# Kernel tuning notes

Measured on AMD Instinct MI355X. Metric: run time of the kernel, lower is better.

Reference implementation:

```python
"""Two consecutive layers of a hybrid post-norm (DeepNorm) decoder trunk.

Each layer has two sub-layers:
  1. Token mixing: a single combined input projection of the normalised residual stream
     whose columns are partitioned into (a) an RWKV-7 time-mixing group (8 heads x 64,
     generalized delta-rule state with data-dependent decay and vector-valued in-context
     learning rate), (b) a DeepSeek-V3-style multi-head latent attention group (8 heads,
     low-rank q and kv latents, decoupled shared rotary key), and (c) two per-channel
     sigmoid gates (one per branch). Each branch is projected to D_MODEL, the branches are
     merged as sigmoid(g_rwkv)*y_rwkv + sigmoid(g_mla)*y_mla, then one output projection.
  2. Channel mixing: gated MLP with a causal depthwise convolution (width 3) between the
     up-projection and the SiLU gate.
Both sub-layers use x <- LayerNorm(alpha*x + f(x)), alpha = (2*DEPTH)**0.25.
16 learned meta tokens are prepended before the first layer and dropped from the output.

Inputs:  x (BATCH, SEQ, D_MODEL) float32, meta tokens (16, D_MODEL), per-layer weights
         stacked along a leading DEPTH axis.
Output:  (BATCH, SEQ, D_MODEL)
"""
import jax, jax.numpy as jnp
from jax import lax
import numpy as np

D_MODEL = 1024
BATCH = 16
SEQ = 4096
DEPTH = 2

N_META = 16

HEAD_DIM = 64
RWKV_HEADS = 8
RWKV_WIDTH = RWKV_HEADS * HEAD_DIM
DECAY_LORA = 64
ICLR_LORA = 64
GATE_LORA = 160
GN_EPS = 64e-5

MLA_HEADS = 8
QK_NOPE_DIM = 64
QK_ROPE_DIM = 32
V_HEAD_DIM = 64
Q_LORA_RANK = 256
KV_LORA_RANK = 256
ROPE_THETA = 10000.0
ATTN_BLOCK = 128
MLA_WIDTH = MLA_HEADS * V_HEAD_DIM

D_FF = 2816
CONV_WIDTH = 3

N_BRANCHES = 2
RWKV_COLS = 3 * RWKV_WIDTH + DECAY_LORA + ICLR_LORA + GATE_LORA
MLA_COLS = Q_LORA_RANK + KV_LORA_RANK + QK_ROPE_DIM
GATE_COLS = N_BRANCHES * D_MODEL
IN_COLS = RWKV_COLS + MLA_COLS + GATE_COLS

DEEPNORM_ALPHA = float((2 * DEPTH) ** 0.25)
DEEPNORM_BETA = float((8 * DEPTH) ** -0.25)
LN_EPS = 1e-5
RMS_EPS = 1e-6


def _layer_norm(x, g, b):
    xf = x.astype(jnp.float32)
    mu = jnp.mean(xf, axis=-1, keepdims=True)
    var = jnp.mean(jnp.square(xf - mu), axis=-1, keepdims=True)
    return ((xf - mu) * lax.rsqrt(var + LN_EPS) * g + b).astype(x.dtype)


def _rms_norm(x, g):
    xf = x.astype(jnp.float32)
    return (xf * lax.rsqrt(jnp.mean(jnp.square(xf), axis=-1, keepdims=True) + RMS_EPS) * g).astype(x.dtype)


def _shift(x, n):
    return jnp.pad(x, ((0, 0), (n, 0), (0, 0)))[:, : x.shape[1]]


def _rope(x, pos):
    half = x.shape[-1] // 2
    inv_freq = ROPE_THETA ** (-jnp.arange(half, dtype=jnp.float32) / half)
    ang = pos.astype(jnp.float32)[:, None] * inv_freq[None, :]
    cos = jnp.cos(ang)[None, :, None, :]
    sin = jnp.sin(ang)[None, :, None, :]
    x1 = x[..., :half].astype(jnp.float32)
    x2 = x[..., half:].astype(jnp.float32)
    return jnp.concatenate([x1 * cos - x2 * sin, x1 * sin + x2 * cos], axis=-1).astype(x.dtype)


def _wkv7_scan(r, decay, k, v, kk, a):
    B, T, H, N = r.shape

    def step(S, inp):
        r_t, w_t, k_t, v_t, kk_t, a_t = inp
        s_kk = jnp.einsum('bhvk,bhk->bhv', S, kk_t)
        S = (S * w_t[:, :, None, :]
             - s_kk[..., :, None] * (kk_t * a_t)[:, :, None, :]
             + v_t[..., :, None] * k_t[:, :, None, :])
        y_t = jnp.einsum('bhvk,bhk->bhv', S, r_t)
        return S, y_t

    xs = tuple(jnp.moveaxis(t, 1, 0) for t in (r, decay, k, v, kk, a))
    S0 = jnp.zeros((B, H, N, N), dtype=r.dtype)
    _, y = lax.scan(step, S0, xs)
    return jnp.moveaxis(y, 0, 1)


def _rwkv7_mix(p, mu, w0, w_lora_up, a0, a_lora_up, g_lora_up, k_k, k_a, r_k, lnx_g, lnx_b):
    B, T, _ = p.shape
    p = p + (_shift(p, 1) - p) * mu
    splits = np.cumsum([RWKV_WIDTH, RWKV_WIDTH, RWKV_WIDTH, DECAY_LORA, ICLR_LORA]).tolist()
    r, k, v, wd, ad, gd = jnp.split(p, splits, axis=-1)
    w_raw = -jax.nn.softplus(-(w0 + jnp.tanh(wd) @ w_lora_up)) - 0.5
    decay = jnp.exp(-jnp.exp(w_raw.astype(jnp.float32))).astype(p.dtype)
    a = jax.nn.sigmoid(a0 + ad @ a_lora_up)
    g = jax.nn.sigmoid(gd) @ g_lora_up

    def heads(t):
        return t.reshape(B, T, RWKV_HEADS, HEAD_DIM)

    kk = heads(k * k_k).astype(jnp.float32)
    kk = (kk / jnp.maximum(jnp.sqrt(jnp.sum(kk * kk, axis=-1, keepdims=True)), 1e-12)).astype(p.dtype)
    k = k * (1.0 + (a - 1.0) * k_a)
    r_h, k_h, v_h, a_h, w_h = heads(r), heads(k), heads(v), heads(a), heads(decay)
    y = _wkv7_scan(r_h, w_h, k_h, v_h, kk, a_h)
    yf = y.astype(jnp.float32)
    ym = jnp.mean(yf, axis=-1, keepdims=True)
    yv = jnp.mean(jnp.square(yf - ym), axis=-1, keepdims=True)
    yn = ((yf - ym) * lax.rsqrt(yv + GN_EPS)).reshape(B, T, RWKV_WIDTH) * lnx_g + lnx_b
    yn = yn.astype(p.dtype)
    bonus = (jnp.sum(r_h * k_h * r_k, axis=-1, keepdims=True) * v_h).reshape(B, T, RWKV_WIDTH)
    return (yn + bonus) * g


def _causal_attention(q, k, v):
    T = q.shape[1]
    scale = 1.0 / float(np.sqrt(q.shape[-1]))
    bounds = [(0, N_META)] + [(s, min(s + ATTN_BLOCK, T)) for s in range(N_META, T, ATTN_BLOCK)]
    outs = []
    for s, e in bounds:
        sc = jnp.einsum('bqhd,bkhd->bhqk', q[:, s:e], k[:, :e],
                        preferred_element_type=jnp.float32) * scale
        causal = jnp.arange(e)[None, :] <= jnp.arange(s, e)[:, None]
        sc = jnp.where(causal[None, None], sc, -jnp.inf)
        probs = jax.nn.softmax(sc, axis=-1).astype(v.dtype)
        outs.append(jnp.einsum('bhqk,bkhd->bqhd', probs, v[:, :e]))
    return jnp.concatenate(outs, axis=1)


def _mla(p, pos, q_norm_g, w_uq, kv_norm_g, w_uk, w_uv):
    B, T, _ = p.shape
    cq, ckv, kr = jnp.split(p, [Q_LORA_RANK, Q_LORA_RANK + KV_LORA_RANK], axis=-1)
    q = (_rms_norm(cq, q_norm_g) @ w_uq).reshape(B, T, MLA_HEADS, QK_NOPE_DIM + QK_ROPE_DIM)
    q = jnp.concatenate([q[..., :QK_NOPE_DIM], _rope(q[..., QK_NOPE_DIM:], pos)], axis=-1)
    ckv = _rms_norm(ckv, kv_norm_g)
    k_nope = (ckv @ w_uk).reshape(B, T, MLA_HEADS, QK_NOPE_DIM)
    v = (ckv @ w_uv).reshape(B, T, MLA_HEADS, V_HEAD_DIM)
    k_rope = _rope(kr[:, :, None, :], pos)
    k = jnp.concatenate([k_nope, jnp.broadcast_to(k_rope, (B, T, MLA_HEADS, QK_ROPE_DIM))], axis=-1)
    return _causal_attention(q, k, v).reshape(B, T, MLA_WIDTH)


def _conv_ffn(x, w_up, conv_w, conv_b, w_down):
    u = x @ w_up
    u = sum(conv_w[CONV_WIDTH - 1 - j] * _shift(u, j) for j in range(CONV_WIDTH)) + conv_b
    gate, val = jnp.split(u, 2, axis=-1)
    return (jax.nn.silu(gate) * val) @ w_down


def setup_inputs(seed: int = 0) -> dict:
    key = jax.random.key(seed)
    ks = iter(list(jax.random.split(key, 48)))
    L = DEPTH
    beta = DEEPNORM_BETA

    def nrm(shape, scale):
        return scale * jax.random.normal(next(ks), shape, jnp.float32)

    def gain(shape):
        return 1.0 + nrm(shape, 0.02)

    def unif(shape, lo, hi):
        return jax.random.uniform(next(ks), shape, jnp.float32, lo, hi)

    return {
        'x': nrm((BATCH, SEQ, D_MODEL), 1.0),
        'meta_tokens': nrm((N_META, D_MODEL), 1.0),
        'ln_in_g': gain((D_MODEL,)),
        'ln_in_b': nrm((D_MODEL,), 0.02),
        'w_in': nrm((L, D_MODEL, IN_COLS), D_MODEL ** -0.5),
        'mu_shift': unif((L, RWKV_COLS), 0.0, 1.0),
        'w0': unif((L, RWKV_WIDTH), -5.0, 1.0),
        'w_lora_up': nrm((L, DECAY_LORA, RWKV_WIDTH), 0.1),
        'a0': nrm((L, RWKV_WIDTH), 0.5),
        'a_lora_up': nrm((L, ICLR_LORA, RWKV_WIDTH), 0.1),
        'g_lora_up': nrm((L, GATE_LORA, RWKV_WIDTH), GATE_LORA ** -0.5),
        'k_k': 0.85 + nrm((L, RWKV_WIDTH), 0.02),
        'k_a': gain((L, RWKV_WIDTH)),
        'r_k': nrm((L, RWKV_HEADS, HEAD_DIM), 0.1),
        'lnx_g': gain((L, RWKV_WIDTH)),
        'lnx_b': nrm((L, RWKV_WIDTH), 0.02),
        'q_norm_g': gain((L, Q_LORA_RANK)),
        'w_uq': nrm((L, Q_LORA_RANK, MLA_HEADS * (QK_NOPE_DIM + QK_ROPE_DIM)), Q_LORA_RANK ** -0.5),
        'kv_norm_g': gain((L, KV_LORA_RANK)),
        'w_uk': nrm((L, KV_LORA_RANK, MLA_HEADS * QK_NOPE_DIM), KV_LORA_RANK ** -0.5),
        'w_uv': nrm((L, KV_LORA_RANK, MLA_HEADS * V_HEAD_DIM), KV_LORA_RANK ** -0.5),
        'w_proj_rwkv': nrm((L, RWKV_WIDTH, D_MODEL), beta * RWKV_WIDTH ** -0.5),
        'w_proj_mla': nrm((L, MLA_WIDTH, D_MODEL), beta * MLA_WIDTH ** -0.5),
        'w_out': nrm((L, D_MODEL, D_MODEL), beta * D_MODEL ** -0.5),
        'ln1_g': gain((L, D_MODEL)),
        'ln1_b': nrm((L, D_MODEL), 0.02),
        'w_up': nrm((L, D_MODEL, 2 * D_FF), D_MODEL ** -0.5),
        'conv_w': nrm((L, CONV_WIDTH, 2 * D_FF), CONV_WIDTH ** -0.5),
        'conv_b': nrm((L, 2 * D_FF), 0.02),
        'w_down': nrm((L, D_FF, D_MODEL), beta * D_FF ** -0.5),
        'ln2_g': gain((L, D_MODEL)),
        'ln2_b': nrm((L, D_MODEL), 0.02),
    }


def reference(x, meta_tokens, ln_in_g, ln_in_b, w_in, mu_shift, w0, w_lora_up, a0, a_lora_up,
              g_lora_up, k_k, k_a, r_k, lnx_g, lnx_b, q_norm_g, w_uq, kv_norm_g, w_uk, w_uv,
              w_proj_rwkv, w_proj_mla, w_out, ln1_g, ln1_b, w_up, conv_w, conv_b, w_down,
              ln2_g, ln2_b):
    B = x.shape[0]
    meta = jnp.broadcast_to(meta_tokens[None].astype(x.dtype), (B, N_META, D_MODEL))
    h = jnp.concatenate([meta, x], axis=1)
    T = h.shape[1]
    pos = jnp.arange(T, dtype=jnp.int32)
    h = _layer_norm(h, ln_in_g, ln_in_b)
    for l in range(DEPTH):
        p = h @ w_in[l]
        p_rwkv, p_mla, p_gate = jnp.split(p, [RWKV_COLS, RWKV_COLS + MLA_COLS], axis=-1)
        y_rwkv = _rwkv7_mix(p_rwkv, mu_shift[l], w0[l], w_lora_up[l], a0[l], a_lora_up[l],
                            g_lora_up[l], k_k[l], k_a[l], r_k[l], lnx_g[l], lnx_b[l])
        y_mla = _mla(p_mla, pos, q_norm_g[l], w_uq[l], kv_norm_g[l], w_uk[l], w_uv[l])
        gate_rwkv, gate_mla = jnp.split(jax.nn.sigmoid(p_gate), N_BRANCHES, axis=-1)
        mixed = gate_rwkv * (y_rwkv @ w_proj_rwkv[l]) + gate_mla * (y_mla @ w_proj_mla[l])
        h = _layer_norm(DEEPNORM_ALPHA * h + mixed @ w_out[l], ln1_g[l], ln1_b[l])
        f = _conv_ffn(h, w_up[l], conv_w[l], conv_b[l], w_down[l])
        h = _layer_norm(DEEPNORM_ALPHA * h + f, ln2_g[l], ln2_b[l])
    return h[:, N_META:]
```

## Files before the change

### kernel.hip

```cpp
#include <hip/hip_runtime.h>
#include <hip/hip_cooperative_groups.h>
#include <cstdio>
#include <cstring>
namespace cg = cooperative_groups;

#ifndef PHMASK
#define PHMASK 0xFFFF
#endif
#ifndef PROBE_FI
#define PROBE_FI 0
#endif
#ifndef REPMASK
#define REPMASK 0
#endif
typedef unsigned short u16;
using bf16x8 = __attribute__((ext_vector_type(8))) short;
using f32x4 = __attribute__((ext_vector_type(4))) float;

constexpr int B_ = 16, SEQ_ = 4096, NMETA_ = 16, T_ = 4112, M_ = B_ * T_, D_ = 1024;
constexpr int PC_ = 2368;
constexpr int PMLA_ = 1824, PKV_ = 2080, PKR_ = 2336;
constexpr int DFF_ = 2816;
constexpr float ALPHA_ = 1.4142135623730951f;

constexpr size_t OFF_H = 0;
constexpr size_t OFF_P = OFF_H + (size_t)M_ * 1024 * 4;
constexpr size_t OFF_DEC = OFF_P + (size_t)M_ * PC_ * 2;
constexpr size_t OFF_AA = OFF_DEC + (size_t)M_ * 512 * 4;
constexpr size_t OFF_GG = OFF_AA + (size_t)M_ * 512 * 2;
constexpr size_t OFF_Q = OFF_GG + (size_t)M_ * 512 * 2;
constexpr size_t OFF_W = OFF_Q + (size_t)M_ * 768 * 2;
constexpr size_t W_IN = 0;
constexpr size_t W_G = W_IN + (size_t)2432 * 1024;
constexpr size_t W_LW = W_G + (size_t)2048 * 1024;
constexpr size_t W_LA = W_LW + (size_t)512 * 64;
constexpr size_t W_LG = W_LA + (size_t)512 * 64;
constexpr size_t W_UQ = W_LG + (size_t)512 * 192;
constexpr size_t W_UK = W_UQ + (size_t)768 * 256;
constexpr size_t W_UV = W_UK + (size_t)512 * 256;
constexpr size_t W_PR = W_UV + (size_t)512 * 256;
constexpr size_t W_PM = W_PR + (size_t)1024 * 512;
constexpr size_t W_OUT = W_PM + (size_t)1024 * 512;
constexpr size_t W_UP = W_OUT + (size_t)1024 * 1024;
constexpr size_t W_DN = W_UP + (size_t)5632 * 1024;
constexpr size_t W_LAYER = W_DN + (size_t)1024 * 2816;
constexpr size_t OFF_ROPE = OFF_W + 2 * W_LAYER * 2;
constexpr size_t OFF_CTR = OFF_ROPE + (size_t)T_ * 16 * 8;
constexpr size_t OFF_ZERO = OFF_CTR + 256;
constexpr size_t OFF_BAR = OFF_ZERO + 8192;
constexpr size_t OFF_HB2 = OFF_BAR + 16384;
constexpr size_t WS_TOTAL = OFF_HB2 + (size_t)512 * 1024 * 2;
constexpr int HB_SPLIT = 65280;

struct Job { const float* src; u16* dst; int ld, c0, K, Kpad, Nv, Np, mode, tile0; };
struct Params {
  const float* in[32];
  float* out;
  char* ws;
  Job jobs[26];
  int nconv;
  int pad0;
};

__constant__ double ROPE_C[16] = {0.15915494309189535, 0.08949940160889101, 0.050329212104487035, 0.0283021958306234,
                                  0.015915494309189534, 0.008949940160889102, 0.005032921210448704, 0.00283021958306234,
                                  0.0015915494309189536, 0.0008949940160889102, 0.0005032921210448703, 0.00028302195830623395,
                                  0.00015915494309189535, 8.949940160889102e-05, 5.0329212104487035e-05, 2.8302195830623396e-05};

__device__ __forceinline__ int launder(int x) { asm volatile("" : "+v"(x)); return x; }
typedef __bf16 bf16x2_t __attribute__((ext_vector_type(2)));
typedef float f32x2_t __attribute__((ext_vector_type(2)));
__device__ __forceinline__ unsigned pk2(float a, float b) {
  f32x2_t v = {a, b};
  bf16x2_t r = __builtin_convertvector(v, bf16x2_t);
  return *(unsigned*)&r;
}
__device__ __forceinline__ u16 f2bf(float f) { return (u16)(pk2(f, 0.f) & 0xffffu); }
__device__ __forceinline__ float bf2f(unsigned h) { return __uint_as_float(h << 16); }
__device__ __forceinline__ float bflo(unsigned w) { return __uint_as_float(w << 16); }
__device__ __forceinline__ float bfhi(unsigned w) { return __uint_as_float(w & 0xffff0000u); }
__device__ __forceinline__ float sigmoidf_(float x) { return 1.0f / (1.0f + __expf(-x)); }

__device__ __forceinline__ int fresh_lane() { int x; asm volatile("v_mbcnt_lo_u32_b32 %0, -1, 0\n\tv_mbcnt_hi_u32_b32 %0, -1, %0" : "=v"(x)); return x; }
#define PHASE_TID const int tid = wave0 * 64 + fresh_lane(); const int lane = tid & 63, wave = tid >> 6; (void)lane; (void)wave;
template <int CTRL>
__device__ __forceinline__ float dppf(float x) {
  return __int_as_float(__builtin_amdgcn_update_dpp(0, __float_as_int(x), CTRL, 0xF, 0xF, true));
}
__device__ __forceinline__ float sum8(float x) {
  x += dppf<0xB1>(x);
  x += dppf<0x4E>(x);
  x += dppf<0x141>(x);
  return x;
}
__device__ __forceinline__ float sum16(float x) {
  x = sum8(x);
  x += dppf<0x140>(x);
  return x;
}
__device__ __forceinline__ float shx(float x, int lane, int o) {
  return __int_as_float(__builtin_amdgcn_ds_bpermute((lane ^ o) << 2, __float_as_int(x)));
}
__device__ __forceinline__ float wave_sum(float x, int lane) {
  x = sum16(x);
  x += shx(x, lane, 16);
  x += shx(x, lane, 32);
  return x;
}

constexpr int BM = 128, BN = 128, BK = 64, LDT = 64;
constexpr int SMEM_BYTES = 73728;

template <int MODE>
struct AL {
  const void* base;
  int ld;
  int row0;
  int t0;
  int kvalid;
  const float* mu;
  int fn;
  struct Raw { uint4 x, y; };
  __device__ __forceinline__ Raw fetch(int r, int k) const {
    Raw w;
    { unsigned z = (MODE == 3) ? (unsigned)launder(0) : 0u; w.x = make_uint4(z, z, z, z); w.y = w.x; }
    if (MODE == 0) {
      const float* p = (const float*)base + (size_t)(row0 + r) * ld + k;
      w.x = *(const uint4*)p;
      w.y = *(const uint4*)(p + 4);
    } else if (MODE == 1) {
      const u16* p = (const u16*)base + (size_t)(row0 + r) * ld + k;
      w.x = *(const uint4*)p;
    } else if (MODE == 4) {
      const float* p = (const float*)base + (size_t)(row0 + r) * ld + k;
      float4 a = *(const float4*)p, b = *(const float4*)(p + 4);
      w.x = make_uint4(pk2(a.x, a.y), pk2(a.z, a.w), pk2(b.x, b.y), pk2(b.z, b.w));
    } else if (MODE == 2) {
      int t = t0 + r;
      if (t >= 0 && t < T_) {
        const float* p = (const float*)base + (size_t)(row0 + t) * ld + k;
        w.x = *(const uint4*)p;
        w.y = *(const uint4*)(p + 4);
      }
    } else {
      int row = row0 + r;
      int t = row % T_;
      if (k < kvalid) {
        const u16* p = (const u16*)base + (size_t)row * ld + k;
        w.x = *(const uint4*)p;
        if (t > 0) w.y = *(const uint4*)(p - ld);
      }
    }
    return w;
  }
  __device__ __forceinline__ uint4 cvt(const Raw& w, int k) const {
    if (MODE == 0 || MODE == 2) {
      uint4 o;
      o.x = pk2(__uint_as_float(w.x.x), __uint_as_float(w.x.y));
      o.y = pk2(__uint_as_float(w.x.z), __uint_as_float(w.x.w));
      o.z = pk2(__uint_as_float(w.y.x), __uint_as_float(w.y.y));
      o.w = pk2(__uint_as_float(w.y.z), __uint_as_float(w.y.w));
      return o;
    } else if (MODE == 1 || MODE == 4) {
      return w.x;
    } else {
      if (k >= kvalid) { unsigned z = (unsigned)launder(0); return make_uint4(z, z, z, z); }
      unsigned cw[4] = {w.x.x, w.x.y, w.x.z, w.x.w};
      unsigned pw[4] = {w.y.x, w.y.y, w.y.z, w.y.w};
      unsigned ow[4];
#pragma unroll
      for (int e = 0; e < 4; e++) {
        float x0 = bflo(cw[e]), x1 = bfhi(cw[e]);
        float p0 = bflo(pw[e]), p1 = bfhi(pw[e]);
        float v0 = x0 + (p0 - x0) * mu[k + 2 * e];
        float v1 = x1 + (p1 - x1) * mu[k + 2 * e + 1];
        if (fn == 0) {
          v0 = 1.0f - 2.0f / (__expf(2.0f * v0) + 1.0f);
          v1 = 1.0f - 2.0f / (__expf(2.0f * v1) + 1.0f);
        } else if (fn == 2) {
          v0 = sigmoidf_(v0);
          v1 = sigmoidf_(v1);
        }
        ow[e] = pk2(v0, v1);
      }
      return make_uint4(ow[0], ow[1], ow[2], ow[3]);
    }
  }
};

template <int NI>
__device__ __forceinline__ void zero_acc(f32x4 (&acc)[4][NI]) {
#pragma unroll
  for (int i = 0; i < 4; i++)
#pragma unroll
    for (int j = 0; j < NI; j++) acc[i][j] = f32x4{0.f, 0.f, 0.f, 0.f};
}

#define REP4(X) X(0) X(1) X(2) X(3)
template <class ALT, int NI>
__device__ __forceinline__ void gemm_loop(f32x4 (&acc)[4][NI], const ALT& al, const u16* __restrict__ Bt, int ldb, int n0,
                                          int K, char* smem, const int tid) {
  const int lane = tid & 63, wave = tid >> 6;
  const int wr = wave >> 1, wc = wave & 1, fr = lane & 15, fq = lane >> 4;
  const int lr = tid >> 3, lk = (tid & 7) * 8, lsw = ((tid & 7) ^ (lr & 7)) * 8;
  u16* sa = (u16*)smem;
  u16* sb = sa + 2 * BM * LDT;
  typename ALT::Raw ra0, ra1, ra2, ra3;
  uint4 rb0 = make_uint4(0,0,0,0), rb1 = rb0, rb2 = rb0, rb3 = rb0;
  const u16* bp = Bt + (size_t)(n0 + lr) * ldb + lk;
#define GL_FETCH(i) ra##i = al.fetch(lr + 32 * i, kf); if (i < NI) rb##i = *(const uint4*)(bp + (size_t)(32 * i) * ldb + kb);
#define GL_STORE(i) *(uint4*)(a_ + (lr + 32 * i) * LDT + lsw) = al.cvt(ra##i, kt * BK + lk); if (i < NI) *(uint4*)(b_ + (lr + 32 * i) * LDT + lsw) = rb##i;
  {
    const int kf = lk, kb = 0;
    REP4(GL_FETCH)
  }
  const int nk = K / BK;
  for (int kt = 0; kt < nk; kt++) {
    u16* a_ = sa + (kt & 1) * BM * LDT;
    u16* b_ = sb + (kt & 1) * BN * LDT;
    REP4(GL_STORE)
    __syncthreads();
    if (kt + 1 < nk) {
      const int kf = (kt + 1) * BK + lk, kb = (kt + 1) * BK;
      REP4(GL_FETCH)
    }
#pragma unroll
    for (int ks = 0; ks < 2; ks++) {
      bf16x8 af[4], bf[NI];
#pragma unroll
      for (int i = 0; i < 4; i++) af[i] = *(const bf16x8*)(a_ + (wr * 64 + i * 16 + fr) * LDT + (((ks * 4 + fq) ^ (fr & 7)) * 8));
#pragma unroll
      for (int i = 0; i < NI; i++) bf[i] = *(const bf16x8*)(b_ + (wc * (NI * 16) + i * 16 + fr) * LDT + (((ks * 4 + fq) ^ (fr & 7)) * 8));
#pragma unroll
      for (int mi = 0; mi < 4; mi++)
#pragma unroll
        for (int ni = 0; ni < NI; ni++)
          acc[mi][ni] = __builtin_amdgcn_mfma_f32_16x16x32_bf16(af[mi], bf[ni], acc[mi][ni], 0, 0, 0);
    }
  }
  __syncthreads();
#undef GL_FETCH
#undef GL_STORE
}


struct ADma { const u16* base; int ld; int row0; int t0; const u16* zero; int mode; const char* wsb; };
constexpr int G3_STAGE = 12288;

template <int NI>
__device__ __forceinline__ void gemm3(f32x4 (&acc)[8][NI], const ADma& a, const u16* __restrict__ Bt, int ldb, int n0, int K,
                                      char* smem, const int tid) {
  const int lane = tid & 63, wave = tid >> 6;
  const int wr = wave >> 1, wc = wave & 1, fr = lane & 15, fq = lane >> 4;
  const int kc8 = ((lane & 3) ^ ((4 - (lane >> 4)) & 3)) * 8;
  const int psw = (fq ^ ((4 - (fr >> 2)) & 3)) * 8;
  u16* sm = (u16*)smem;
  const u16* ap0 = nullptr;
  unsigned ao0 = 0, ao1 = 0, ao2 = 0, ao3 = 0;
  if (a.mode == 0) {
    ap0 = a.base + (size_t)(a.row0 + wave * 64 + (lane >> 2)) * a.ld + kc8;
  } else {
    const unsigned bo = (unsigned)((const char*)a.base - a.wsb), zo = (unsigned)((const char*)a.zero - a.wsb) + kc8 * 2;
#define G3_AP(j)                                                                          \
    {                                                                                     \
      int t = a.t0 + wave * 64 + j * 16 + (lane >> 2);                                    \
      ao##j = (t >= 0 && t < T_) ? bo + (unsigned)(((a.row0 + t) * a.ld + kc8) * 2) : zo; \
    }
    REP4(G3_AP)
#undef G3_AP
  }
  const u16* bp0 = Bt + (size_t)(n0 + wave * (8 * NI) + (lane >> 2)) * ldb + kc8;
  const size_t astep = (size_t)16 * a.ld;
  const size_t bstep = (size_t)16 * ldb;
#define G3_ISSUE(j)                                                                                                              \
  __builtin_amdgcn_global_load_lds((a.mode == 0) ? (const unsigned*)(ap0 + j * astep + kof) : (const unsigned*)(a.wsb + ao##j + kof * 2), (unsigned*)(st_ + (wave * 64 + j * 16) * 32 + lane * 8), 16, 0, 0); \
  if (2 * j < NI) __builtin_amdgcn_global_load_lds((const unsigned*)(bp0 + j * bstep + kof), (unsigned*)(st_ + 8192 + (wave * (8 * NI) + j * 16) * 32 + lane * 8), 16, 0, 0);
  const int nk = K / 32;
  asm volatile("s_waitcnt vmcnt(0)" ::: "memory");
  {
    const int kof = 0;
    u16* st_ = sm;
    REP4(G3_ISSUE)
  }
  if (nk > 1) {
    const int kof = 32;
    u16* st_ = sm + G3_STAGE;
    REP4(G3_ISSUE)
  }
  int cur = 0, nxt = 2;
  const unsigned lds0 = (unsigned)(size_t)(__attribute__((address_space(3))) char*)smem;
  const unsigned aoff = lds0 + (unsigned)(((wr * 128 + fr) * 32 + psw) * 2);
  const unsigned boff = lds0 + 16384u + (unsigned)(((wc * (NI * 16) + fr) * 32 + psw) * 2);
#define G3_DSR(dst, addr, off) asm volatile("ds_read_b128 %0, %1 offset:" #off : "=v"(dst) : "v"(addr))
  for (int kt = 0; kt < nk; kt++) {
    if (kt + 1 < nk) {
      if (NI == 4) asm volatile("s_waitcnt vmcnt(6)" ::: "memory");
      else asm volatile("s_waitcnt vmcnt(5)" ::: "memory");
    } else {
      asm volatile("s_waitcnt vmcnt(0)" ::: "memory");
    }
    __builtin_amdgcn_s_barrier();
    if (kt + 2 < nk) {
      const int kof = (kt + 2) * 32;
      u16* st_ = sm + nxt * G3_STAGE;
      REP4(G3_ISSUE)
    }
    const unsigned aaddr = aoff + (unsigned)cur * (G3_STAGE * 2);
    const unsigned baddr = boff + (unsigned)cur * (G3_STAGE * 2);
    bf16x8 af[8], bf[NI];
    G3_DSR(af[0], aaddr, 0); G3_DSR(af[1], aaddr, 1024); G3_DSR(af[2], aaddr, 2048); G3_DSR(af[3], aaddr, 3072);
    G3_DSR(af[4], aaddr, 4096); G3_DSR(af[5], aaddr, 5120); G3_DSR(af[6], aaddr, 6144); G3_DSR(af[7], aaddr, 7168);
    G3_DSR(bf[0], baddr, 0); G3_DSR(bf[1], baddr, 1024);
    if (NI == 4) {
      G3_DSR(bf[NI - 2], baddr, 2048); G3_DSR(bf[NI - 1], baddr, 3072);
      asm volatile("s_waitcnt lgkmcnt(0)"
                   : "+v"(af[0]), "+v"(af[1]), "+v"(af[2]), "+v"(af[3]), "+v"(af[4]), "+v"(af[5]), "+v"(af[6]), "+v"(af[7]),
                     "+v"(bf[0]), "+v"(bf[1]), "+v"(bf[NI - 2]), "+v"(bf[NI - 1]));
    } else {
      asm volatile("s_waitcnt lgkmcnt(0)"
                   : "+v"(af[0]), "+v"(af[1]), "+v"(af[2]), "+v"(af[3]), "+v"(af[4]), "+v"(af[5]), "+v"(af[6]), "+v"(af[7]),
                     "+v"(bf[0]), "+v"(bf[1]));
    }
#pragma unroll
    for (int mi = 0; mi < 8; mi++)
#pragma unroll
      for (int ni = 0; ni < NI; ni++)
        acc[mi][ni] = __builtin_amdgcn_mfma_f32_16x16x32_bf16(af[mi], bf[ni], acc[mi][ni], 0, 0, 0);
    cur = (cur == 2) ? 0 : cur + 1;
    nxt = (nxt == 2) ? 0 : nxt + 1;
  }
  asm volatile("s_waitcnt lgkmcnt(0)" ::: "memory");
  __syncthreads();
#undef G3_DSR
#undef G3_ISSUE
}

template <int NI>
__device__ __forceinline__ void zero_acc8(f32x4 (&acc)[8][NI]) {
#pragma unroll
  for (int i = 0; i < 8; i++)
#pragma unroll
    for (int j = 0; j < NI; j++) acc[i][j] = f32x4{0.f, 0.f, 0.f, 0.f};
}


__device__ __forceinline__ bool map_tile(int i, int nblk, int MT, int NT, int& mt, int& nt) {
  const int locs = nblk >> 3;
  const int xcd = blockIdx.x & 7, loc = blockIdx.x >> 3;
  const int q = (i * 8 + xcd) * locs + loc;
  if (q >= MT * NT) return false;
  const int nfull = NT >> 3, per = MT * 8;
  if (q < nfull * per) {
    int pp = q / per, r = q - pp * per;
    mt = r >> 3;
    nt = pp * 8 + (r & 7);
  } else {
    int r = q - nfull * per;
    int w = NT - nfull * 8;
    mt = r / w;
    nt = nfull * 8 + (r - mt * w);
  }
  return true;
}

#define ACC_COORDS const int wr = wave >> 1, wc = wave & 1, fr = lane & 15, fq = lane >> 4;

__device__ __forceinline__ void conv_tile(const Params& p, int t, char* smem, const int tid) {
  int j = 0;
#pragma unroll 1
  for (int i = 1; i < 26; i++)
    if (t >= p.jobs[i].tile0) j = i;
  const Job& jb = p.jobs[j];
  float(*tile)[33] = (float(*)[33])smem;
  int local = t - jb.tile0;
  int nkt = jb.Kpad >> 5;
  int kt = local % nkt, nt = local / nkt;
  int tx = tid & 31, ty = tid >> 5;
  int n = nt * 32 + tx;
  int col;
  if (jb.mode == 0) col = jb.c0 + n;
  else { int jn = n >> 7, i = n & 127; col = (i < 64) ? (64 * jn + i) : (DFF_ + 64 * jn + (i - 64)); }
#pragma unroll
  for (int i = 0; i < 4; i++) {
    int k = kt * 32 + ty + 8 * i;
    float v = 0.f;
    if (k < jb.K && n < jb.Nv) v = jb.src[(size_t)k * jb.ld + col];
    tile[ty + 8 * i][tx] = v;
  }
  __syncthreads();
#pragma unroll
  for (int i = 0; i < 4; i++) {
    int nn = nt * 32 + ty + 8 * i;
    int k = kt * 32 + tx;
    jb.dst[(size_t)nn * jb.Kpad + k] = f2bf(tile[tx][ty + 8 * i]);
  }
  __syncthreads();
}

__device__ __forceinline__ void ln_row(const float* __restrict__ src, const float* __restrict__ g,
                                       const float* __restrict__ b, float* __restrict__ dst, int lane, u16* __restrict__ dstb = nullptr) {
  float4 v[4];
  float s = 0.f;
#pragma unroll
  for (int i = 0; i < 4; i++) {
    v[i] = *(const float4*)(src + i * 256 + lane * 4);
    s += v[i].x + v[i].y + v[i].z + v[i].w;
  }
  float mean = wave_sum(s, lane) * (1.0f / 1024.0f);
  float q = 0.f;
#pragma unroll
  for (int i = 0; i < 4; i++) {
    float a = v[i].x - mean, b2 = v[i].y - mean, c = v[i].z - mean, d = v[i].w - mean;
    q += a * a + b2 * b2 + c * c + d * d;
  }
  float rstd = rsqrtf(wave_sum(q, lane) * (1.0f / 1024.0f) + 1e-5f);
#pragma unroll
  for (int i = 0; i < 4; i++) {
    float4 gg = *(const float4*)(g + i * 256 + lane * 4);
    float4 bb = *(const float4*)(b + i * 256 + lane * 4);
    float4 o;
    o.x = (v[i].x - mean) * rstd * gg.x + bb.x;
    o.y = (v[i].y - mean) * rstd * gg.y + bb.y;
    o.z = (v[i].z - mean) * rstd * gg.z + bb.z;
    o.w = (v[i].w - mean) * rstd * gg.w + bb.w;
    *(float4*)(dst + i * 256 + lane * 4) = o;
    if (dstb) *(uint2*)(dstb + i * 256 + lane * 4) = make_uint2(pk2(o.x, o.y), pk2(o.z, o.w));
  }
}

struct ScanIn {
  float kk[16][64], wr[16][64], w[16][64], kt[16][64], kka[16][64], v[16][64], g[16][64];
  float c[16][4];
};
struct ScanRaw { uint2 r, k, v, rp, kp, vp, a, g; float4 dec; };

__device__ __forceinline__ ScanRaw scan_fetch(const u16* __restrict__ P, const float* __restrict__ DEC,
                                              const u16* __restrict__ AA, const u16* __restrict__ GG, int rowbase, int t,
                                              int hc) {
  ScanRaw w;
  size_t row = (size_t)(rowbase + t);
  const u16* pp = P + row * PC_ + hc;
  w.r = *(const uint2*)(pp);
  w.k = *(const uint2*)(pp + 512);
  w.v = *(const uint2*)(pp + 1024);
  if (t > 0) {
    w.rp = *(const uint2*)(pp - PC_);
    w.kp = *(const uint2*)(pp - PC_ + 512);
    w.vp = *(const uint2*)(pp - PC_ + 1024);
  } else {
    w.rp = make_uint2(0, 0); w.kp = make_uint2(0, 0); w.vp = make_uint2(0, 0);
  }
  w.dec = *(const float4*)(DEC + row * 512 + hc);
  w.a = *(const uint2*)(AA + row * 512 + hc);
  w.g = *(const uint2*)(GG + row * 512 + hc);
  return w;
}

__device__ __forceinline__ void unpack4(uint2 u, float (&o)[4]) {
  o[0] = bflo(u.x); o[1] = bfhi(u.x); o[2] = bflo(u.y); o[3] = bfhi(u.y);
}

__device__ __forceinline__ void scan_unit(const Params& p, int l, int bh, char* smem, const int tid) {
  const int lane = tid & 63, wave = tid >> 6;
  const int b = bh >> 3, h = bh & 7;
  const int rowbase = b * T_;
  const u16* P = (const u16*)(p.ws + OFF_P);
  const float* DEC = (const float*)(p.ws + OFF_DEC);
  const u16* AA = (const u16*)(p.ws + OFF_AA);
  const u16* GG = (const u16*)(p.ws + OFF_GG);
  u16* YR = (u16*)(p.ws + OFF_AA);
  ScanIn* in = (ScanIn*)smem;
  float(*ybuf)[64] = (float(*)[64])(smem + 2 * sizeof(ScanIn));
  const int tl = tid >> 4, kq = tid & 15, hc = h * 64 + kq * 4;
  float mu_r[4], mu_k[4], mu_v[4], kkw[4], kaw[4], omk[4], rkw[4], lg[4], lb[4];
  {
    const float* mu = p.in[5] + (size_t)l * 1824;
#pragma unroll
    for (int e = 0; e < 4; e++) {
      mu_r[e] = mu[hc + e];
      mu_k[e] = mu[512 + hc + e];
      mu_v[e] = mu[1024 + hc + e];
      kkw[e] = p.in[11][l * 512 + hc + e];
      kaw[e] = p.in[12][l * 512 + hc + e];
      omk[e] = 1.0f - kaw[e];
      rkw[e] = p.in[13][l * 512 + hc + e];
      lg[e] = p.in[14][l * 512 + hc + e];
      lb[e] = p.in[15][l * 512 + hc + e];
    }
  }
  const int rp = lane >> 3, ks = lane & 7, row0 = wave * 16 + rp * 2;
  float S[2][8];
#pragma unroll
  for (int i = 0; i < 2; i++)
#pragma unroll
    for (int e = 0; e < 8; e++) S[i][e] = 0.f;

  auto stage = [&](const ScanRaw& w, ScanIn& dst) {
    float r[4], k[4], v[4], rq[4], kp[4], vp[4], a[4], g[4];
    unpack4(w.r, r); unpack4(w.k, k); unpack4(w.v, v);
    unpack4(w.rp, rq); unpack4(w.kp, kp); unpack4(w.vp, vp);
    unpack4(w.a, a); unpack4(w.g, g);
    float dec[4] = {w.dec.x, w.dec.y, w.dec.z, w.dec.w};
    float kkr[4], ss = 0.f;
#pragma unroll
    for (int e = 0; e < 4; e++) {
      r[e] = r[e] + (rq[e] - r[e]) * mu_r[e];
      k[e] = k[e] + (kp[e] - k[e]) * mu_k[e];
      v[e] = v[e] + (vp[e] - v[e]) * mu_v[e];
      kkr[e] = k[e] * kkw[e];
      ss += kkr[e] * kkr[e];
    }
    ss = sum16(ss);
    float inv = 1.0f / fmaxf(sqrtf(ss), 1e-12f);
    float c1 = 0.f, c2 = 0.f, c3 = 0.f;
    float kk[4], ktl[4], kka[4], wr[4];
#pragma unroll
    for (int e = 0; e < 4; e++) {
      kk[e] = kkr[e] * inv;
      ktl[e] = k[e] * fmaf(a[e], kaw[e], omk[e]);
      kka[e] = kk[e] * a[e];
      wr[e] = dec[e] * r[e];
      c1 += kka[e] * r[e];
      c2 += ktl[e] * r[e];
      c3 += r[e] * ktl[e] * rkw[e];
    }
    c1 = sum16(c1); c2 = sum16(c2); c3 = sum16(c3);
    *(float4*)&dst.kk[tl][kq * 4] = make_float4(kk[0], kk[1], kk[2], kk[3]);
    *(float4*)&dst.wr[tl][kq * 4] = make_float4(wr[0], wr[1], wr[2], wr[3]);
    *(float4*)&dst.w[tl][kq * 4] = make_float4(dec[0], dec[1], dec[2], dec[3]);
    *(float4*)&dst.kt[tl][kq * 4] = make_float4(ktl[0], ktl[1], ktl[2], ktl[3]);
    *(float4*)&dst.kka[tl][kq * 4] = make_float4(kka[0], kka[1], kka[2], kka[3]);
    *(float4*)&dst.v[tl][kq * 4] = make_float4(v[0], v[1], v[2], v[3]);
    *(float4*)&dst.g[tl][kq * 4] = make_float4(g[0], g[1], g[2], g[3]);
    if (kq == 0) *(float4*)&dst.c[tl][0] = make_float4(c1, c2, c3, 0.f);
  };

  {
    ScanRaw w0 = scan_fetch(P, DEC, AA, GG, rowbase, tl, hc);
    stage(w0, in[0]);
  }
  __syncthreads();
  constexpr int NCH = T_ / 16;
  for (int c = 0; c < NCH; c++) {
    ScanIn& cur = in[c & 1];
    ScanRaw nx;
    const bool have_next = (c + 1 < NCH);
    if (have_next) nx = scan_fetch(P, DEC, AA, GG, rowbase, (c + 1) * 16 + tl, hc);
#pragma unroll 2
    for (int s = 0; s < 16; s++) {
      float kk[8], wr[8], w[8], kt[8], kka[8];
      *(float4*)&kk[0] = *(const float4*)&cur.kk[s][ks * 8];
      *(float4*)&kk[4] = *(const float4*)&cur.kk[s][ks * 8 + 4];
      *(float4*)&wr[0] = *(const float4*)&cur.wr[s][ks * 8];
      *(float4*)&wr[4] = *(const float4*)&cur.wr[s][ks * 8 + 4];
      *(float4*)&w[0] = *(const float4*)&cur.w[s][ks * 8];
      *(float4*)&w[4] = *(const float4*)&cur.w[s][ks * 8 + 4];
      *(float4*)&kt[0] = *(const float4*)&cur.kt[s][ks * 8];
      *(float4*)&kt[4] = *(const float4*)&cur.kt[s][ks * 8 + 4];
      *(float4*)&kka[0] = *(const float4*)&cur.kka[s][ks * 8];
      *(float4*)&kka[4] = *(const float4*)&cur.kka[s][ks * 8 + 4];
      float2 vv = *(const float2*)&cur.v[s][row0];
      float2 cc = *(const float2*)&cur.c[s][0];
      float vr[2] = {vv.x, vv.y};
      float d1[2], d2[2];
#pragma unroll
      for (int i = 0; i < 2; i++) {
        float a0 = 0.f, a1 = 0.f, b0 = 0.f, b1 = 0.f;
#pragma unroll
        for (int e = 0; e < 8; e += 2) {
          a0 = fmaf(S[i][e], kk[e], a0);
          a1 = fmaf(S[i][e + 1], kk[e + 1], a1);
          b0 = fmaf(S[i][e], wr[e], b0);
          b1 = fmaf(S[i][e + 1], wr[e + 1], b1);
        }
        d1[i] = sum8(a0 + a1);
        d2[i] = sum8(b0 + b1);
      }
#pragma unroll
      for (int i = 0; i < 2; i++) {
        float skk = d1[i];
        float y = d2[i] - skk * cc.x + vr[i] * cc.y;
        if (ks == 0) ybuf[s][row0 + i] = y;
#pragma unroll
        for (int e = 0; e < 8; e++) S[i][e] = fmaf(S[i][e], w[e], fmaf(-skk, kka[e], vr[i] * kt[e]));
      }
    }
    __syncthreads();
    {
      float4 y4 = *(const float4*)&ybuf[tl][kq * 4];
      float y[4] = {y4.x, y4.y, y4.z, y4.w};
      float mean = sum16(y[0] + y[1] + y[2] + y[3]) * (1.0f / 64.0f);
      float q = 0.f;
#pragma unroll
      for (int e = 0; e < 4; e++) { y[e] -= mean; q += y[e] * y[e]; }
      float rstd = rsqrtf(sum16(q) * (1.0f / 64.0f) + 64e-5f);
      float c3 = cur.c[tl][2];
      float4 v4 = *(const float4*)&cur.v[tl][kq * 4];
      float4 g4 = *(const float4*)&cur.g[tl][kq * 4];
      float vv[4] = {v4.x, v4.y, v4.z, v4.w};
      float gg[4] = {g4.x, g4.y, g4.z, g4.w};
      float o[4];
#pragma unroll
      for (int e = 0; e < 4; e++) o[e] = (y[e] * rstd * lg[e] + lb[e] + c3 * vv[e]) * gg[e];
      size_t row = (size_t)(rowbase + c * 16 + tl);
      *(uint2*)(YR + row * 512 + hc) = make_uint2(pk2(o[0], o[1]), pk2(o[2], o[3]));
    }
    if (have_next) stage(nx, in[(c + 1) & 1]);
    __syncthreads();
  }
}

constexpr int KLD = 104, VLD = 72;
struct AttnSmem { u16 k[2][64 * KLD]; u16 v[2][64 * VLD]; };

__device__ __forceinline__ void attn_unit(const Params& p, int bh, int qi, char* smem, const int tid) {
  const int lane = tid & 63, wave = tid >> 6;
  const int fr = lane & 15, fq = lane >> 4;
  const int b = bh >> 3, h = bh & 7;
  const int rowbase = b * T_;
  u16* P = (u16*)(p.ws + OFF_P);
  const u16* Q = (const u16*)(p.ws + OFF_Q);
  const u16* KN = (const u16*)p.out;
  const u16* VT = (const u16*)p.out + (size_t)M_ * 512;
  const float2* ROPE = (const float2*)(p.ws + OFF_ROPE);
  AttnSmem* sm = (AttnSmem*)smem;
  const int qs = (qi == 0) ? 0 : 16 + (qi - 1) * 128;
  const int qn = (qi == 0) ? 16 : 128;
  const int q0 = qs + wave * 32;
  const bool wave_valid = (wave * 32 < qn);
  const int nkt = (qs + qn - 1) / 64 + 1;

  bf16x8 qf[2][3];
#pragma unroll
  for (int qb = 0; qb < 2; qb++) {
    int query = min(q0 + qb * 16 + fr, T_ - 1);
    const u16* qp = Q + (size_t)(rowbase + query) * 768 + h * 96;
    uint4 a0 = *(const uint4*)(qp + fq * 8);
    uint4 a1 = *(const uint4*)(qp + 32 + fq * 8);
    uint4 own = *(const uint4*)(qp + 64 + fq * 8);
    uint4 oth = *(const uint4*)(qp + 64 + (fq ^ 2) * 8);
    unsigned ow[4] = {own.x, own.y, own.z, own.w};
    unsigned tw[4] = {oth.x, oth.y, oth.z, oth.w};
    unsigned rw[4];
    const float2* rp = ROPE + (size_t)query * 16 + (fq & 1) * 8;
#pragma unroll
    for (int e = 0; e < 4; e++) {
      float2 cs0 = rp[2 * e], cs1 = rp[2 * e + 1];
      float o0 = bflo(ow[e]), o1 = bfhi(ow[e]);
      float t0 = bflo(tw[e]), t1 = bfhi(tw[e]);
      float r0, r1;
      if (fq < 2) { r0 = o0 * cs0.x - t0 * cs0.y; r1 = o1 * cs1.x - t1 * cs1.y; }
      else { r0 = t0 * cs0.y + o0 * cs0.x; r1 = t1 * cs1.y + o1 * cs1.x; }
      rw[e] = pk2(r0, r1);
    }
    uint4 a2 = make_uint4(rw[0], rw[1], rw[2], rw[3]);
    qf[qb][0] = *(bf16x8*)&a0;
    qf[qb][1] = *(bf16x8*)&a1;
    qf[qb][2] = *(bf16x8*)&a2;
  }

  f32x4 O[4][2];
#pragma unroll
  for (int i = 0; i < 4; i++)
#pragma unroll
    for (int j = 0; j < 2; j++) O[i][j] = f32x4{0.f, 0.f, 0.f, 0.f};
  float mrun[2] = {-1e30f, -1e30f}, lrun[2] = {0.f, 0.f};
  const float sc = 1.4426950408889634f / 9.797958971132712f;

  uint4 rk[3], rv[2];
  auto fetch_tile = [&](int kt) {
#pragma unroll
    for (int i = 0; i < 3; i++) {
      int c = tid + 256 * i;
      int key = c / 12, cc = c % 12;
      int t = kt * 64 + key;
      uint4 val = make_uint4(0, 0, 0, 0);
      if (t < T_) {
        size_t row = (size_t)(rowbase + t);
        if (cc < 8) val = *(const uint4*)(KN + row * 512 + h * 64 + cc * 8);
        else val = *(const uint4*)(P + row * PC_ + PKR_ + (cc - 8) * 8);
      }
      rk[i] = val;
    }
#pragma unroll
    for (int i = 0; i < 2; i++) {
      int c = tid + 256 * i;
      int dv = c >> 3, cc = c & 7;
      int t = kt * 64 + cc * 8;
      uint4 val = make_uint4(0, 0, 0, 0);
      if (t < T_) val = *(const uint4*)(VT + ((size_t)bh * 64 + dv) * T_ + t);
      rv[i] = val;
    }
  };
  auto store_tile = [&](int buf) {
#pragma unroll
    for (int i = 0; i < 3; i++) {
      int c = tid + 256 * i;
      int key = c / 12, cc = c % 12;
      *(uint4*)(&sm->k[buf][key * KLD + cc * 8]) = rk[i];
    }
#pragma unroll
    for (int i = 0; i < 2; i++) {
      int c = tid + 256 * i;
      int dv = c >> 3, cc = c & 7;
      *(uint4*)(&sm->v[buf][dv * VLD + cc * 8]) = rv[i];
    }
  };

  fetch_tile(0);
  for (int kt = 0; kt < nkt; kt++) {
    const int buf = kt & 1;
    store_tile(buf);
    __syncthreads();
    if (kt + 1 < nkt) fetch_tile(kt + 1);
    if (wave_valid && kt * 64 <= q0 + 31) {
      const u16* Ks = sm->k[buf];
      const u16* Vs = sm->v[buf];
      f32x4 s[4][2];
#pragma unroll
      for (int i = 0; i < 4; i++)
#pragma unroll
        for (int j = 0; j < 2; j++) s[i][j] = f32x4{0.f, 0.f, 0.f, 0.f};
#pragma unroll
      for (int ks = 0; ks < 3; ks++)
#pragma unroll
        for (int kb = 0; kb < 4; kb++) {
          bf16x8 kf = *(const bf16x8*)(Ks + (kb * 16 + fr) * KLD + ks * 32 + fq * 8);
#pragma unroll
          for (int qb = 0; qb < 2; qb++) s[kb][qb] = __builtin_amdgcn_mfma_f32_16x16x32_bf16(kf, qf[qb][ks], s[kb][qb], 0, 0, 0);
        }
      const bool need_mask = (kt * 64 + 63 > q0);
      unsigned pfw[2][2][4];
#pragma unroll
      for (int qb = 0; qb < 2; qb++) {
        const int query = q0 + qb * 16 + fr;
        float mx = -1e30f;
#pragma unroll
        for (int kb = 0; kb < 4; kb++)
#pragma unroll
          for (int j = 0; j < 4; j++) {
            float v = s[kb][qb][j] * sc;
            if (need_mask) {
              int key = kt * 64 + kb * 16 + fq * 4 + j;
              if (key > query) v = -1e30f;
            }
            s[kb][qb][j] = v;
            mx = fmaxf(mx, v);
          }
        mx = fmaxf(mx, shx(mx, lane, 16));
        mx = fmaxf(mx, shx(mx, lane, 32));
        float mnew = fmaxf(mrun[qb], mx);
        float alpha = exp2f(mrun[qb] - mnew);
        mrun[qb] = mnew;
        float ps = 0.f;
#pragma unroll
        for (int kb = 0; kb < 4; kb++) {
          float p0 = exp2f(s[kb][qb][0] - mnew), p1 = exp2f(s[kb][qb][1] - mnew);
          float p2 = exp2f(s[kb][qb][2] - mnew), p3 = exp2f(s[kb][qb][3] - mnew);
          ps += (p0 + p1) + (p2 + p3);
          pfw[qb][kb >> 1][(kb & 1) * 2 + 0] = pk2(p0, p1);
          pfw[qb][kb >> 1][(kb & 1) * 2 + 1] = pk2(p2, p3);
        }
        lrun[qb] = lrun[qb] * alpha + ps;
#pragma unroll
        for (int dvb = 0; dvb < 4; dvb++) {
          O[dvb][qb][0] *= alpha; O[dvb][qb][1] *= alpha; O[dvb][qb][2] *= alpha; O[dvb][qb][3] *= alpha;
        }
      }
#pragma unroll
      for (int s2 = 0; s2 < 2; s2++)
#pragma unroll
        for (int dvb = 0; dvb < 4; dvb++) {
          const u16* vp = Vs + (dvb * 16 + fr) * VLD + s2 * 32 + fq * 4;
          uint2 v0 = *(const uint2*)vp;
          uint2 v1 = *(const uint2*)(vp + 16);
          uint4 vv = make_uint4(v0.x, v0.y, v1.x, v1.y);
          bf16x8 vf = *(bf16x8*)&vv;
#pragma unroll
          for (int qb = 0; qb < 2; qb++) {
            uint4 pw = make_uint4(pfw[qb][s2][0], pfw[qb][s2][1], pfw[qb][s2][2], pfw[qb][s2][3]);
            O[dvb][qb] = __builtin_amdgcn_mfma_f32_16x16x32_bf16(vf, *(bf16x8*)&pw, O[dvb][qb], 0, 0, 0);
          }
        }
    }
  }
  __syncthreads();
  if (wave_valid) {
#pragma unroll
    for (int qb = 0; qb < 2; qb++) {
      float l = lrun[qb];
      l += shx(l, lane, 16);
      l += shx(l, lane, 32);
      float inv = 1.0f / l;
      int query = q0 + qb * 16 + fr;
      if (query < qs + qn) {
        u16* op = P + (size_t)(rowbase + query) * PC_ + PMLA_ + h * 64 + fq * 4;
#pragma unroll
        for (int dvb = 0; dvb < 4; dvb++) {
          *(uint2*)(op + dvb * 16) =
              make_uint2(pk2(O[dvb][qb][0] * inv, O[dvb][qb][1] * inv), pk2(O[dvb][qb][2] * inv, O[dvb][qb][3] * inv));
        }
      }
    }
  }
}

#define XB_TMO      128
#define XB_XCNT(j)  (256  + 64 * (j))
#define XB_XSUB(j)  (1280 + 64 * (j))
#define XB_XGEN(j)  (2304 + 64 * (j))
#define XB_TOP      3328
#define XB_TOPGEN   3392
#define XCD_BAR_WORDS 3456
#define XB_SPIN_CAP (1u << 18)
#define LAS __attribute__((address_space(3)))

__device__ __forceinline__ unsigned xb_ld(unsigned* p)              { return __hip_atomic_load(p, __ATOMIC_RELAXED, __HIP_MEMORY_SCOPE_AGENT); }
__device__ __forceinline__ unsigned xb_add(unsigned* p, unsigned v) { return __hip_atomic_fetch_add(p, v, __ATOMIC_RELAXED, __HIP_MEMORY_SCOPE_AGENT); }
__device__ __forceinline__ unsigned xb_xcc_id() { return (unsigned)__builtin_amdgcn_s_getreg((3 << 11) | 20) & 0xFu; }
#define XB_SPIN(cond, bar) do { unsigned _sp = 0; while (cond) { __builtin_amdgcn_s_sleep(1); \
    if ((++_sp & 255u) == 0u) { if (xb_ld(&(bar)[XB_TMO])) break; if (_sp > XB_SPIN_CAP) { atomicAdd(&(bar)[XB_TMO], 1u); break; } } } } while (0)

struct XcdBarrier {
    unsigned* bar; unsigned x;
    volatile LAS unsigned* st;
};

__device__ __forceinline__ XcdBarrier xcd_barrier_post(unsigned* bar, volatile LAS unsigned* st) {
    XcdBarrier b; b.bar = bar; b.x = xb_xcc_id(); b.st = st;
    if (threadIdx.x == 0) (void)xb_add(&bar[XB_XCNT(b.x)], 1u);
    return b;
}
__device__ __forceinline__ void xcd_barrier_complete(unsigned* bar, unsigned x, unsigned& nloc, unsigned& nx) {
    const unsigned G = gridDim.x * gridDim.y * gridDim.z;
    unsigned sum, cnt, mine, sp = 0u;
    for (;;) {
        sum = 0u; cnt = 0u; mine = 0u;
#pragma unroll
        for (unsigned j = 0; j < 16; ++j) { const unsigned c = xb_ld(&bar[XB_XCNT(j)]); sum += c; cnt += (c > 0u) ? 1u : 0u; mine = (j == x) ? c : mine; }
        if (sum == G) break;
        __builtin_amdgcn_s_sleep(1);
        if ((++sp & 255u) == 0u) { if (xb_ld(&bar[XB_TMO])) break; if (sp > XB_SPIN_CAP) { atomicAdd(&bar[XB_TMO], 1u); break; } }
    }
    nloc = mine > 0u ? mine : 1u; nx = cnt > 0u ? cnt : 1u;
}

__device__ __forceinline__ void xcd_barrier(const XcdBarrier& b, const int tid_) {
    asm volatile("s_waitcnt vmcnt(0)" ::: "memory");
    __syncthreads();
    if (tid_ == 0) {
        unsigned* bar = b.bar;
        __builtin_amdgcn_s_waitcnt(0);
        unsigned nloc = b.st[0], nx = b.st[1];
        if (nloc == 0u) { xcd_barrier_complete(bar, b.x, nloc, nx); b.st[0] = nloc; b.st[1] = nx; }
        const unsigned old = xb_add(&bar[XB_XSUB(b.x)], 1u);
        const unsigned gen = old / nloc;
        if (old + 1u == (gen + 1u) * nloc) {
            __builtin_amdgcn_fence(__ATOMIC_RELEASE, "agent");
            asm volatile("s_waitcnt vmcnt(0)" ::: "memory");
            const unsigned og = xb_add(&bar[XB_TOP], 1u);
            const unsigned tg = og / nx;
            if (og + 1u == (tg + 1u) * nx) xb_add(&bar[XB_TOPGEN], 1u);
            else XB_SPIN(xb_ld(&bar[XB_TOPGEN]) == tg, bar);
            __builtin_amdgcn_fence(__ATOMIC_ACQUIRE, "agent");
            xb_add(&bar[XB_XGEN(b.x)], 1u);
            asm volatile("s_waitcnt vmcnt(0)" ::: "memory");
        } else {
            XB_SPIN(xb_ld(&bar[XB_XGEN(b.x)]) == gen, bar);
            __builtin_amdgcn_fence(__ATOMIC_ACQUIRE, "agent");
            asm volatile("s_waitcnt vmcnt(0)" ::: "memory");
        }
    }
    __syncthreads();
}


__global__ void __launch_bounds__(256, 2) mega(Params p) {
  cg::grid_group grid = cg::this_grid();
  __shared__ __attribute__((aligned(16))) char smem[SMEM_BYTES];
  __shared__ int s_unit;
  __shared__ uint4 xb_words;
  if (threadIdx.x == 0) xb_words = make_uint4(0u, 0u, 0u, 0u);
  __syncthreads();
  (void)xcd_barrier_post((unsigned*)(p.ws + OFF_BAR), (volatile LAS unsigned*)&xb_words);
#define XB_SYNC() do { XcdBarrier xb_; xb_.bar = (unsigned*)(p.ws + OFF_BAR); xb_.x = xb_xcc_id(); xb_.st = (volatile LAS unsigned*)&xb_words; xcd_barrier(xb_, wave0 * 64 + fresh_lane()); } while (0)
  int wave0 = __builtin_amdgcn_readfirstlane((int)(threadIdx.x >> 6));
  asm volatile("" : "+s"(wave0));
  const int nblk = gridDim.x;
  float* H = (float*)(p.ws + OFF_H);
  u16* P = (u16*)(p.ws + OFF_P);
  float* DEC = (float*)(p.ws + OFF_DEC);
  u16* AA = (u16*)(p.ws + OFF_AA);
  u16* GG = (u16*)(p.ws + OFF_GG);
  u16* Q = (u16*)(p.ws + OFF_Q);
  u16* MIX = (u16*)(p.ws + OFF_DEC);
  u16* HB1 = (u16*)p.out + (size_t)2 * M_ * 512;
  u16* HB2 = (u16*)(p.ws + OFF_HB2);
  u16* HBH = (u16*)(p.ws + OFF_AA);
  const u16* ZERO = (const u16*)(p.ws + OFF_ZERO);
  u16* ACT = (u16*)(p.ws + OFF_P);
  float2* ROPE = (float2*)(p.ws + OFF_ROPE);
  int* CTR = (int*)(p.ws + OFF_CTR);
  u16* KN = (u16*)p.out;
  u16* VT = KN + (size_t)M_ * 512;
  u16* YR = AA;

  {
  PHASE_TID
  for (int t = blockIdx.x; t < p.nconv; t += nblk) conv_tile(p, t, smem, tid);
  for (int i = blockIdx.x * 256 + tid; i < T_ * 16; i += nblk * 256) {
    int t = i >> 4, f = i & 15;
    double rev = (double)t * ROPE_C[f];
    rev -= floor(rev);
    float r = (float)rev;
    ROPE[i] = make_float2(__builtin_amdgcn_cosf(r), __builtin_amdgcn_sinf(r));
  }
  for (int row = blockIdx.x * 4 + wave; row < M_; row += nblk * 4) {
    int b = row / T_, t = row % T_;
    const float* src = (t < NMETA_) ? (p.in[1] + (size_t)t * 1024) : (p.in[0] + ((size_t)b * SEQ_ + (t - NMETA_)) * 1024);
    ln_row(src, p.in[2], p.in[3], H + (size_t)row * 1024, lane, (row < HB_SPLIT) ? HB1 + (size_t)row * 1024 : HB2 + (size_t)(row - HB_SPLIT) * 1024);
  }
  if (blockIdx.x == 0 && tid < 16) CTR[tid] = 0;
  if (blockIdx.x == 1) { for (int i = tid; i < 2048; i += 256) ((unsigned*)(p.ws + OFF_ZERO))[i] = 0u; }
  }
  grid.sync();

#pragma unroll 1
  for (int ph_ = 0; ph_ < 20; ph_++) {
    const int l = ph_ / 10, kph = ph_ - l * 10;
    const u16* WL = (const u16*)(p.ws + OFF_W) + (size_t)l * W_LAYER;
    if (kph == 0) {
    PHASE_TID
    for (int it_ = 0; it_ * nblk < 257 * 19; it_++) {
      int mt, nt;
      if (!map_tile(it_, nblk, 257, 19, mt, nt)) continue;
      f32x4 acc[8][4];
      zero_acc8(acc);
      ADma al = ADma{(mt < 255) ? HB1 : HB2, 1024, (mt < 255) ? mt * 256 : mt * 256 - HB_SPLIT, 0, ZERO, 0};
      gemm3(acc, al, WL + W_IN, 1024, nt * 128, 1024, smem, tid);
      ACC_COORDS
#pragma unroll
      for (int mi = 0; mi < 8; mi++)
#pragma unroll
        for (int ni = 0; ni < 4; ni++) {
          int col = nt * 128 + wc * 64 + ni * 16 + fr;
          if (col < PC_) {
#pragma unroll
            for (int j = 0; j < 4; j++) {
              int row = mt * 256 + wr * 128 + mi * 16 + fq * 4 + j;
              P[(size_t)row * PC_ + col] = f2bf(acc[mi][ni][j]);
            }
          }
        }
    }
    }
    if (kph == 1) {
    PHASE_TID
    {
      const float* qg = p.in[16] + l * 256;
      const float* kvg = p.in[18] + l * 256;
      for (int row = blockIdx.x * 4 + wave; row < M_; row += nblk * 4) {
        u16* pr = P + (size_t)row * PC_;
        uint2 cq = *(const uint2*)(pr + PMLA_ + lane * 4);
        uint2 ckv = *(const uint2*)(pr + PKV_ + lane * 4);
        float a[4], c[4];
        unpack4(cq, a);
        unpack4(ckv, c);
        float s1 = a[0] * a[0] + a[1] * a[1] + a[2] * a[2] + a[3] * a[3];
        float s2 = c[0] * c[0] + c[1] * c[1] + c[2] * c[2] + c[3] * c[3];
        s1 = wave_sum(s1, lane);
        s2 = wave_sum(s2, lane);
        float r1 = rsqrtf(s1 * (1.0f / 256.0f) + 1e-6f), r2 = rsqrtf(s2 * (1.0f / 256.0f) + 1e-6f);
        float4 g1 = *(const float4*)(qg + lane * 4), g2 = *(const float4*)(kvg + lane * 4);
        *(uint2*)(pr + PMLA_ + lane * 4) = make_uint2(pk2(a[0] * r1 * g1.x, a[1] * r1 * g1.y), pk2(a[2] * r1 * g1.z, a[3] * r1 * g1.w));
        *(uint2*)(pr + PKV_ + lane * 4) = make_uint2(pk2(c[0] * r2 * g2.x, c[1] * r2 * g2.y), pk2(c[2] * r2 * g2.z, c[3] * r2 * g2.w));
        if (lane < 16) {
          int t = row % T_;
          float x1 = bf2f(pr[PKR_ + lane]), x2 = bf2f(pr[PKR_ + 16 + lane]);
          float2 cs = ROPE[t * 16 + lane];
          pr[PKR_ + lane] = f2bf(x1 * cs.x - x2 * cs.y);
          pr[PKR_ + 16 + lane] = f2bf(x1 * cs.y + x2 * cs.x);
        }
      }
      const float* mu = p.in[5] + (size_t)l * 1824;
      for (int tile = blockIdx.x; tile < 514 * 12; tile += nblk) {
        int mt = tile / 12, sub = tile % 12, which = sub >> 2, nt = sub & 3;
        f32x4 acc[4][4];
        zero_acc(acc);
        ACC_COORDS
        if (which == 0) {
          AL<3> al{P + 1536, PC_, mt * 128, 0, 64, mu + 1536, 0};
          gemm_loop(acc, al, WL + W_LW, 64, nt * 128, 64, smem, tid);
          const float* w0 = p.in[6] + l * 512;
#pragma unroll
          for (int mi = 0; mi < 4; mi++)
#pragma unroll
            for (int ni = 0; ni < 4; ni++) {
              int col = nt * 128 + wc * 64 + ni * 16 + fr;
              float w0c = w0[col];
#pragma unroll
              for (int j = 0; j < 4; j++) {
                int row = mt * 128 + wr * 64 + mi * 16 + fq * 4 + j;
                float x = -(acc[mi][ni][j] + w0c);
                float sp = fmaxf(x, 0.f) + log1pf(__expf(-fabsf(x)));
                float wraw = -sp - 0.5f;
                DEC[(size_t)row * 512 + col] = __expf(-__expf(wraw));
              }
            }
        } else if (which == 1) {
          AL<3> al{P + 1600, PC_, mt * 128, 0, 64, mu + 1600, 1};
          gemm_loop(acc, al, WL + W_LA, 64, nt * 128, 64, smem, tid);
          const float* a0 = p.in[8] + l * 512;
#pragma unroll
          for (int mi = 0; mi < 4; mi++)
#pragma unroll
            for (int ni = 0; ni < 4; ni++) {
              int col = nt * 128 + wc * 64 + ni * 16 + fr;
              float a0c = a0[col];
#pragma unroll
              for (int j = 0; j < 4; j++) {
                int row = mt * 128 + wr * 64 + mi * 16 + fq * 4 + j;
                AA[(size_t)row * 512 + col] = f2bf(sigmoidf_(acc[mi][ni][j] + a0c));
              }
            }
        } else {
          AL<3> al{P + 1664, PC_, mt * 128, 0, 160, mu + 1664, 2};
          gemm_loop(acc, al, WL + W_LG, 192, nt * 128, 192, smem, tid);
#pragma unroll
          for (int mi = 0; mi < 4; mi++)
#pragma unroll
            for (int ni = 0; ni < 4; ni++) {
              int col = nt * 128 + wc * 64 + ni * 16 + fr;
#pragma unroll
              for (int j = 0; j < 4; j++) {
                int row = mt * 128 + wr * 64 + mi * 16 + fq * 4 + j;
                GG[(size_t)row * 512 + col] = f2bf(acc[mi][ni][j]);
              }
            }
        }
      }
    }
    }
    if (kph == 2) {
    PHASE_TID
    for (int it_ = 0; it_ * nblk < 257 * 14; it_++) {
      int mt, sub;
      if (!map_tile(it_, nblk, 257, 14, mt, sub)) continue;
      f32x4 acc[8][4];
      zero_acc8(acc);
      ACC_COORDS
      if (sub < 6) {
        ADma al{P + PMLA_, PC_, mt * 256, 0, ZERO, 0};
        gemm3(acc, al, WL + W_UQ, 256, sub * 128, 256, smem, tid);
#pragma unroll
        for (int mi = 0; mi < 8; mi++)
#pragma unroll
          for (int ni = 0; ni < 4; ni++) {
            int col = sub * 128 + wc * 64 + ni * 16 + fr;
#pragma unroll
            for (int j = 0; j < 4; j++) {
              int row = mt * 256 + wr * 128 + mi * 16 + fq * 4 + j;
              Q[(size_t)row * 768 + col] = f2bf(acc[mi][ni][j]);
            }
          }
      } else if (sub < 10) {
        int nt = sub - 6;
        ADma al{P + PKV_, PC_, mt * 256, 0, ZERO, 0};
        gemm3(acc, al, WL + W_UK, 256, nt * 128, 256, smem, tid);
#pragma unroll
        for (int mi = 0; mi < 8; mi++)
#pragma unroll
          for (int ni = 0; ni < 4; ni++) {
            int col = nt * 128 + wc * 64 + ni * 16 + fr;
#pragma unroll
            for (int j = 0; j < 4; j++) {
              int row = mt * 256 + wr * 128 + mi * 16 + fq * 4 + j;
              KN[(size_t)row * 512 + col] = f2bf(acc[mi][ni][j]);
            }
          }
      } else {
        int nt = sub - 10;
        ADma al{P + PKV_, PC_, mt * 256, 0, ZERO, 0};
        gemm3(acc, al, WL + W_UV, 256, nt * 128, 256, smem, tid);
#pragma unroll
        for (int mi = 0; mi < 8; mi++)
#pragma unroll
          for (int ni = 0; ni < 4; ni++) {
            int col = nt * 128 + wc * 64 + ni * 16 + fr;
            int row = mt * 256 + wr * 128 + mi * 16 + fq * 4;
            int b = row / T_, t = row % T_;
            size_t o = ((size_t)(b * 512 + col)) * T_ + t;
            *(uint2*)(VT + o) = make_uint2(pk2(acc[mi][ni][0], acc[mi][ni][1]), pk2(acc[mi][ni][2], acc[mi][ni][3]));
          }
      }
    }
    }
    if (kph == 3) {
    PHASE_TID
    {
      const int xcd = blockIdx.x & 7;
      const int total = 16 + 16 * 33;
      while (true) {
        if (tid == 0) s_unit = atomicAdd(&CTR[l * 8 + xcd], 1);
        __syncthreads();
        int u = s_unit;
        __syncthreads();
        if (u >= total) break;
        if (u < 16) scan_unit(p, l, xcd * 16 + u, smem, tid);
        else {
          int v = u - 16;
          int g = v / 66, w = v - g * 66;
          attn_unit(p, xcd * 16 + g * 2 + (w & 1), 32 - (w >> 1), smem, tid);
        }
        __syncthreads();
      }
    }
    }
    if (kph == 4) {
    PHASE_TID
    for (int it_ = 0; it_ * nblk < 257 * 16; it_++) {
      int mt, nt;
      if (!map_tile(it_, nblk, 257, 16, mt, nt)) continue;
      f32x4 acc[8][2];
      unsigned sg[8][2][2];
      ADma alh = ADma{(mt < 255) ? HB1 : HB2, 1024, (mt < 255) ? mt * 256 : mt * 256 - HB_SPLIT, 0, ZERO, 0};
      zero_acc8(acc);
      const int tid1 = launder(tid);
      gemm3(acc, alh, WL + W_G, 1024, nt * 64, 1024, smem, tid1);
#pragma unroll
      for (int mi = 0; mi < 8; mi++)
#pragma unroll
        for (int ni = 0; ni < 2; ni++) {
          sg[mi][ni][0] = pk2(sigmoidf_(acc[mi][ni][0]), sigmoidf_(acc[mi][ni][1]));
          sg[mi][ni][1] = pk2(sigmoidf_(acc[mi][ni][2]), sigmoidf_(acc[mi][ni][3]));
        }
      zero_acc8(acc);
      {
        ADma aly{YR, 512, mt * 256, 0, ZERO, 0};
        const int tid2 = launder(tid);
      gemm3(acc, aly, WL + W_PR, 512, nt * 64, 512, smem, tid2);
      }
{ const int tidq = launder(tid); const int lane = tidq & 63, wave = tidq >> 6; ACC_COORDS
#pragma unroll
      for (int mi = 0; mi < 8; mi++)
#pragma unroll
        for (int ni = 0; ni < 2; ni++) {
          int col = nt * 64 + wc * 32 + ni * 16 + fr;
          int row = mt * 256 + wr * 128 + mi * 16 + fq * 4;
          MIX[(size_t)(row + 0) * 1024 + col] = f2bf(bflo(sg[mi][ni][0]) * acc[mi][ni][0]);
          MIX[(size_t)(row + 1) * 1024 + col] = f2bf(bfhi(sg[mi][ni][0]) * acc[mi][ni][1]);
          MIX[(size_t)(row + 2) * 1024 + col] = f2bf(bflo(sg[mi][ni][1]) * acc[mi][ni][2]);
          MIX[(size_t)(row + 3) * 1024 + col] = f2bf(bfhi(sg[mi][ni][1]) * acc[mi][ni][3]);
        }
      }
      zero_acc8(acc);
      const int tid3 = launder(tid);
      gemm3(acc, alh, WL + W_G, 1024, 1024 + nt * 64, 1024, smem, tid3);
#pragma unroll
      for (int mi = 0; mi < 8; mi++)
#pragma unroll
        for (int ni = 0; ni < 2; ni++) {
          sg[mi][ni][0] = pk2(sigmoidf_(acc[mi][ni][0]), sigmoidf_(acc[mi][ni][1]));
          sg[mi][ni][1] = pk2(sigmoidf_(acc[mi][ni][2]), sigmoidf_(acc[mi][ni][3]));
        }
      zero_acc8(acc);
      {
        ADma alm{P + PMLA_, PC_, mt * 256, 0, ZERO, 0};
        const int tid4 = launder(tid);
      gemm3(acc, alm, WL + W_PM, 512, nt * 64, 512, smem, tid4);
      }
{ const int tidq = launder(tid); const int lane = tidq & 63, wave = tidq >> 6; ACC_COORDS
#pragma unroll
      for (int mi = 0; mi < 8; mi++)
#pragma unroll
        for (int ni = 0; ni < 2; ni++) {
          int col = nt * 64 + wc * 32 + ni * 16 + fr;
          int row = mt * 256 + wr * 128 + mi * 16 + fq * 4;
          float o0 = bf2f(MIX[(size_t)(row + 0) * 1024 + col]) + bflo(sg[mi][ni][0]) * acc[mi][ni][0];
          float o1 = bf2f(MIX[(size_t)(row + 1) * 1024 + col]) + bfhi(sg[mi][ni][0]) * acc[mi][ni][1];
          float o2 = bf2f(MIX[(size_t)(row + 2) * 1024 + col]) + bflo(sg[mi][ni][1]) * acc[mi][ni][2];
          float o3 = bf2f(MIX[(size_t)(row + 3) * 1024 + col]) + bfhi(sg[mi][ni][1]) * acc[mi][ni][3];
          MIX[(size_t)(row + 0) * 1024 + col] = f2bf(o0);
          MIX[(size_t)(row + 1) * 1024 + col] = f2bf(o1);
          MIX[(size_t)(row + 2) * 1024 + col] = f2bf(o2);
          MIX[(size_t)(row + 3) * 1024 + col] = f2bf(o3);
        }
      }
    }
    }
    if (kph == 5) {
    PHASE_TID
    for (int prb_ = (PROBE_FI ? 0 : 1); prb_ < 2; prb_++)
    for (int it_ = 0; it_ * nblk < 257 * 8; it_++) {
      int mt, nt;
      if (!map_tile(it_, nblk, 257, 8, mt, nt)) continue;
      f32x4 acc[8][4];
      zero_acc8(acc);
      ACC_COORDS
      ADma al{MIX, 1024, mt * 256, 0, ZERO, 0};
      gemm3(acc, al, WL + W_OUT, 1024, nt * 128, 1024, smem, tid);
#pragma unroll
      for (int mi = 0; mi < 8; mi++)
#pragma unroll
        for (int ni = 0; ni < 4; ni++) {
          int col = nt * 128 + wc * 64 + ni * 16 + fr;
#pragma unroll
          for (int j = 0; j < 4; j++) {
            int row = mt * 256 + wr * 128 + mi * 16 + fq * 4 + j;
            float* hp = H + (size_t)row * 1024 + col;
            float* dp = (prb_ == 0) ? (p.out + (size_t)(row & 65535) * 1024 + col) : hp;
            *dp = ALPHA_ * (*hp) + acc[mi][ni][j];
          }
        }
    }
    }
    if (kph == 6) {
    PHASE_TID
    for (int row = blockIdx.x * 4 + wave; row < M_; row += nblk * 4)
      ln_row(H + (size_t)row * 1024, p.in[24] + l * 1024, p.in[25] + l * 1024, H + (size_t)row * 1024, lane, HBH + (size_t)row * 1024);
    }
    if (kph == 7) {
    PHASE_TID
    {
      const float* cw = p.in[27] + (size_t)l * 3 * 5632;
      const float* cb = p.in[28] + (size_t)l * 5632;
      for (int it_ = 0; it_ * nblk < 272 * 44; it_++) {
        int rest, nt;
        if (!map_tile(it_, nblk, 272, 44, rest, nt)) continue;
        int it = rest % 17, b = rest / 17;
        int t0 = 254 * it - 2;
        f32x4 acc[8][4];
        zero_acc8(acc);
        ADma al{HBH, 1024, b * T_, t0, ZERO, 1, p.ws};
        gemm3(acc, al, WL + W_UP, 1024, nt * 128, 1024, smem, tid);
        ACC_COORDS
        float(*ut)[132] = (float(*)[132])smem;
        const int tidh = launder(tid);
        const int c = tidh & 63, rg = tidh >> 6;
        const int gcol = nt * 64 + c, vcol = DFF_ + nt * 64 + c;
        const float g0 = cw[gcol], g1 = cw[5632 + gcol], g2 = cw[2 * 5632 + gcol], gb = cb[gcol];
        const float v0 = cw[vcol], v1 = cw[5632 + vcol], v2 = cw[2 * 5632 + vcol], vb = cb[vcol];
#pragma unroll 1
        for (int half = 0; half < 2; half++) {
          float carry = 0.f;
          if (half == 1) carry = ut[126 + (tid >> 7)][tid & 127];
          __syncthreads();
          if (half == 1) ut[tid >> 7][tid & 127] = carry;
          if (wr == half) {
#pragma unroll
            for (int mi = 0; mi < 8; mi++)
#pragma unroll
              for (int ni = 0; ni < 4; ni++)
#pragma unroll
                for (int j = 0; j < 4; j++) ut[half * 2 + mi * 16 + fq * 4 + j][wc * 64 + ni * 16 + fr] = acc[mi][ni][j];
          }
          __syncthreads();
          const int nq = half ? 130 : 128;
          int qs = 2 + rg * 32, qe = min(qs + 32, nq);
          float ga = ut[qs - 2][c], gbp = ut[qs - 1][c];
          float va = ut[qs - 2][64 + c], vbp = ut[qs - 1][64 + c];
          for (int q = qs; q < qe; q++) {
            float gc = ut[q][c], vc = ut[q][64 + c];
            int t = t0 + half * 126 + q;
            if (t < T_) {
              float gate = g0 * ga + g1 * gbp + g2 * gc + gb;
              float val = v0 * va + v1 * vbp + v2 * vc + vb;
              float av = gate * sigmoidf_(gate) * val;
              ACT[(size_t)(b * T_ + t) * DFF_ + gcol] = f2bf(av);
            }
            ga = gbp; gbp = gc; va = vbp; vbp = vc;
          }
        }
        __syncthreads();
      }
    }
    }
    if (kph == 8) {
    PHASE_TID
    for (int prb_ = (PROBE_FI ? 0 : 1); prb_ < 2; prb_++)
    for (int it_ = 0; it_ * nblk < 257 * 8; it_++) {
      int mt, nt;
      if (!map_tile(it_, nblk, 257, 8, mt, nt)) continue;
      f32x4 acc[8][4];
      zero_acc8(acc);
      ACC_COORDS
      ADma al{ACT, DFF_, mt * 256, 0, ZERO, 0};
      gemm3(acc, al, WL + W_DN, DFF_, nt * 128, DFF_, smem, tid);
#pragma unroll
      for (int mi = 0; mi < 8; mi++)
#pragma unroll
        for (int ni = 0; ni < 4; ni++) {
          int col = nt * 128 + wc * 64 + ni * 16 + fr;
#pragma unroll
          for (int j = 0; j < 4; j++) {
            int row = mt * 256 + wr * 128 + mi * 16 + fq * 4 + j;
            float* hp = H + (size_t)row * 1024 + col;
            float* dp = (prb_ == 0) ? (p.out + (size_t)(row & 65535) * 1024 + col) : hp;
            *dp = ALPHA_ * (*hp) + acc[mi][ni][j];
          }
        }
    }
    }
    if (kph == 9) {
    PHASE_TID
    if (l == 0) {
      for (int row = blockIdx.x * 4 + wave; row < M_; row += nblk * 4)
        ln_row(H + (size_t)row * 1024, p.in[30], p.in[31], H + (size_t)row * 1024, lane, (row < HB_SPLIT) ? HB1 + (size_t)row * 1024 : HB2 + (size_t)(row - HB_SPLIT) * 1024);
    } else {
      for (int row = blockIdx.x * 4 + wave; row < M_; row += nblk * 4) {
        int b = row / T_, t = row % T_;
        if (t >= NMETA_)
          ln_row(H + (size_t)row * 1024, p.in[30] + 1024, p.in[31] + 1024, p.out + ((size_t)b * SEQ_ + (t - NMETA_)) * 1024, lane);
      }
    }
    }
    if (ph_ != 19) XB_SYNC();
  }
}

extern "C" void kernel_launch(void* const* d_in, const int* in_sizes, int n_in, void* d_out, int out_size, void* d_ws,
                              size_t ws_size, hipStream_t stream) {
  static int grid_blocks = 0;
  if (!grid_blocks) {
    int dev = 0, cus = 0, per_cu = 0;
    hipGetDevice(&dev);
    hipDeviceGetAttribute(&cus, hipDeviceAttributeMultiprocessorCount, dev);
    hipOccupancyMaxActiveBlocksPerMultiprocessor(&per_cu, mega, 256, 0);
    if (per_cu > 2) per_cu = 2;
    grid_blocks = cus * per_cu;
  }
  if (ws_size < WS_TOTAL) fprintf(stderr, "workspace too small: %zu < %zu\n", ws_size, (size_t)WS_TOTAL);
  Params p;
  memset(&p, 0, sizeof(p));
  for (int i = 0; i < 32; i++) p.in[i] = (const float*)d_in[i];
  p.out = (float*)d_out;
  p.ws = (char*)d_ws;
  u16* wb = (u16*)((char*)d_ws + OFF_W);
  int nj = 0, tiles = 0;
  auto add = [&](const float* src, size_t dst_off, int ld, int c0, int K, int Kpad, int Nv, int Np, int mode) {
    Job& j = p.jobs[nj++];
    j.src = src; j.dst = wb + dst_off; j.ld = ld; j.c0 = c0; j.K = K; j.Kpad = Kpad; j.Nv = Nv; j.Np = Np; j.mode = mode;
    j.tile0 = tiles;
    tiles += (Kpad / 32) * (Np / 32);
  };
  for (int l = 0; l < 2; l++) {
    size_t o = (size_t)l * W_LAYER;
    const float* w_in = (const float*)d_in[4] + (size_t)l * 1024 * 4416;
    add(w_in, o + W_IN, 4416, 0, 1024, 1024, 2368, 2432, 0);
    add(w_in, o + W_G, 4416, 2368, 1024, 1024, 2048, 2048, 0);
    add((const float*)d_in[7] + (size_t)l * 64 * 512, o + W_LW, 512, 0, 64, 64, 512, 512, 0);
    add((const float*)d_in[9] + (size_t)l * 64 * 512, o + W_LA, 512, 0, 64, 64, 512, 512, 0);
    add((const float*)d_in[10] + (size_t)l * 160 * 512, o + W_LG, 512, 0, 160, 192, 512, 512, 0);
    add((const float*)d_in[17] + (size_t)l * 256 * 768, o + W_UQ, 768, 0, 256, 256, 768, 768, 0);
    add((const float*)d_in[19] + (size_t)l * 256 * 512, o + W_UK, 512, 0, 256, 256, 512, 512, 0);
    add((const float*)d_in[20] + (size_t)l * 256 * 512, o + W_UV, 512, 0, 256, 256, 512, 512, 0);
    add((const float*)d_in[21] + (size_t)l * 512 * 1024, o + W_PR, 1024, 0, 512, 512, 1024, 1024, 0);
    add((const float*)d_in[22] + (size_t)l * 512 * 1024, o + W_PM, 1024, 0, 512, 512, 1024, 1024, 0);
    add((const float*)d_in[23] + (size_t)l * 1024 * 1024, o + W_OUT, 1024, 0, 1024, 1024, 1024, 1024, 0);
    add((const float*)d_in[26] + (size_t)l * 1024 * 5632, o + W_UP, 5632, 0, 1024, 1024, 5632, 5632, 1);
    add((const float*)d_in[29] + (size_t)l * 2816 * 1024, o + W_DN, 1024, 0, 2816, 2816, 1024, 1024, 0);
  }
  p.nconv = tiles;
  hipMemsetAsync((char*)d_ws + OFF_BAR, 0, 16384, stream);
  void* args[] = {&p};
  hipError_t e = hipLaunchCooperativeKernel((void*)mega, dim3(grid_blocks), dim3(256), args, 0, stream);
  if (e != hipSuccess) fprintf(stderr, "cooperative launch failed: %s (grid %d)\n", hipGetErrorString(e), grid_blocks);
}
```

Before: 12.75 ms.

## Swap MFMA operands for vectorized epilogue stores and tune scan, softmax, layernorm

The GEMM core now swaps the MFMA A/B operands so that each lane holds four consecutive columns. This lets every epilogue (projection, Q/KV, MIX, residual add, conv staging) write packed uint2/float4 stores instead of scalar strided ones. The GEMM also splits its LDS wait so the first half of the MFMAs can start before the remaining A fragments arrive. The RWKV scan keeps its per-channel constants in LDS, uses packed float2 math and batches the ybuf writes. The attention softmax folds the scale into the exp and skips the rescale when the row max is unchanged, and layernorm handles two rows per wave. A PROBE_HOT experiment block is also added but is off by default.

```diff
diff --git a/kernel.hip b/kernel.hip
--- a/kernel.hip
+++ b/kernel.hip
@@ -6,6 +6,9 @@
 
 #ifndef PHMASK
 #define PHMASK 0xFFFF
+#endif
+#ifndef PROBE_HOT
+#define PROBE_HOT 0
 #endif
 #ifndef PROBE_FI
 #define PROBE_FI 0
@@ -247,7 +250,7 @@
 struct ADma { const u16* base; int ld; int row0; int t0; const u16* zero; int mode; const char* wsb; };
 constexpr int G3_STAGE = 12288;
 
-template <int NI>
+template <int NI, bool SWAP = true>
 __device__ __forceinline__ void gemm3(f32x4 (&acc)[8][NI], const ADma& a, const u16* __restrict__ Bt, int ldb, int n0, int K,
                                       char* smem, const int tid) {
   const int lane = tid & 63, wave = tid >> 6;
@@ -309,23 +312,28 @@
     const unsigned baddr = boff + (unsigned)cur * (G3_STAGE * 2);
     bf16x8 af[8], bf[NI];
     G3_DSR(af[0], aaddr, 0); G3_DSR(af[1], aaddr, 1024); G3_DSR(af[2], aaddr, 2048); G3_DSR(af[3], aaddr, 3072);
+    G3_DSR(bf[0], baddr, 0); G3_DSR(bf[1], baddr, 1024);
+    if (NI == 4) { G3_DSR(bf[NI - 2], baddr, 2048); G3_DSR(bf[NI - 1], baddr, 3072); }
     G3_DSR(af[4], aaddr, 4096); G3_DSR(af[5], aaddr, 5120); G3_DSR(af[6], aaddr, 6144); G3_DSR(af[7], aaddr, 7168);
-    G3_DSR(bf[0], baddr, 0); G3_DSR(bf[1], baddr, 1024);
     if (NI == 4) {
-      G3_DSR(bf[NI - 2], baddr, 2048); G3_DSR(bf[NI - 1], baddr, 3072);
-      asm volatile("s_waitcnt lgkmcnt(0)"
-                   : "+v"(af[0]), "+v"(af[1]), "+v"(af[2]), "+v"(af[3]), "+v"(af[4]), "+v"(af[5]), "+v"(af[6]), "+v"(af[7]),
-                     "+v"(bf[0]), "+v"(bf[1]), "+v"(bf[NI - 2]), "+v"(bf[NI - 1]));
+      asm volatile("s_waitcnt lgkmcnt(4)"
+                   : "+v"(af[0]), "+v"(af[1]), "+v"(af[2]), "+v"(af[3]), "+v"(bf[0]), "+v"(bf[1]), "+v"(bf[NI - 2]), "+v"(bf[NI - 1]));
     } else {
-      asm volatile("s_waitcnt lgkmcnt(0)"
-                   : "+v"(af[0]), "+v"(af[1]), "+v"(af[2]), "+v"(af[3]), "+v"(af[4]), "+v"(af[5]), "+v"(af[6]), "+v"(af[7]),
-                     "+v"(bf[0]), "+v"(bf[1]));
-    }
-#pragma unroll
-    for (int mi = 0; mi < 8; mi++)
+      asm volatile("s_waitcnt lgkmcnt(4)" : "+v"(af[0]), "+v"(af[1]), "+v"(af[2]), "+v"(af[3]), "+v"(bf[0]), "+v"(bf[1]));
+    }
+#pragma unroll
+    for (int mi = 0; mi < 4; mi++)
 #pragma unroll
       for (int ni = 0; ni < NI; ni++)
-        acc[mi][ni] = __builtin_amdgcn_mfma_f32_16x16x32_bf16(af[mi], bf[ni], acc[mi][ni], 0, 0, 0);
+        acc[mi][ni] = SWAP ? __builtin_amdgcn_mfma_f32_16x16x32_bf16(bf[ni], af[mi], acc[mi][ni], 0, 0, 0)
+                           : __builtin_amdgcn_mfma_f32_16x16x32_bf16(af[mi], bf[ni], acc[mi][ni], 0, 0, 0);
+    asm volatile("s_waitcnt lgkmcnt(0)" : "+v"(af[4]), "+v"(af[5]), "+v"(af[6]), "+v"(af[7]));
+#pragma unroll
+    for (int mi = 4; mi < 8; mi++)
+#pragma unroll
+      for (int ni = 0; ni < NI; ni++)
+        acc[mi][ni] = SWAP ? __builtin_amdgcn_mfma_f32_16x16x32_bf16(bf[ni], af[mi], acc[mi][ni], 0, 0, 0)
+                           : __builtin_amdgcn_mfma_f32_16x16x32_bf16(af[mi], bf[ni], acc[mi][ni], 0, 0, 0);
     cur = (cur == 2) ? 0 : cur + 1;
     nxt = (nxt == 2) ? 0 : nxt + 1;
   }
@@ -428,6 +436,46 @@
   }
 }
 
+__device__ __forceinline__ void ln_row2(const float* __restrict__ srcA, const float* __restrict__ srcB, const float* __restrict__ g,
+                                        const float* __restrict__ b, float* dstA, float* dstB, int lane, u16* dbA, u16* dbB) {
+  float4 va[4], vb[4];
+  float sa = 0.f, sb = 0.f;
+#pragma unroll
+  for (int i = 0; i < 4; i++) {
+    va[i] = *(const float4*)(srcA + i * 256 + lane * 4);
+    vb[i] = *(const float4*)(srcB + i * 256 + lane * 4);
+  }
+#pragma unroll
+  for (int i = 0; i < 4; i++) {
+    sa += va[i].x + va[i].y + va[i].z + va[i].w;
+    sb += vb[i].x + vb[i].y + vb[i].z + vb[i].w;
+  }
+  const float ma = wave_sum(sa, lane) * (1.0f / 1024.0f), mb = wave_sum(sb, lane) * (1.0f / 1024.0f);
+  float qa = 0.f, qb = 0.f;
+#pragma unroll
+  for (int i = 0; i < 4; i++) {
+    va[i].x -= ma; va[i].y -= ma; va[i].z -= ma; va[i].w -= ma;
+    vb[i].x -= mb; vb[i].y -= mb; vb[i].z -= mb; vb[i].w -= mb;
+    qa += va[i].x * va[i].x + va[i].y * va[i].y + va[i].z * va[i].z + va[i].w * va[i].w;
+    qb += vb[i].x * vb[i].x + vb[i].y * vb[i].y + vb[i].z * vb[i].z + vb[i].w * vb[i].w;
+  }
+  const float ra = rsqrtf(wave_sum(qa, lane) * (1.0f / 1024.0f) + 1e-5f), rb = rsqrtf(wave_sum(qb, lane) * (1.0f / 1024.0f) + 1e-5f);
+#pragma unroll
+  for (int i = 0; i < 4; i++) {
+    float4 gg = *(const float4*)(g + i * 256 + lane * 4);
+    float4 bb = *(const float4*)(b + i * 256 + lane * 4);
+    float4 oa, ob;
+    oa.x = va[i].x * ra * gg.x + bb.x; oa.y = va[i].y * ra * gg.y + bb.y; oa.z = va[i].z * ra * gg.z + bb.z; oa.w = va[i].w * ra * gg.w + bb.w;
+    ob.x = vb[i].x * rb * gg.x + bb.x; ob.y = vb[i].y * rb * gg.y + bb.y; ob.z = vb[i].z * rb * gg.z + bb.z; ob.w = vb[i].w * rb * gg.w + bb.w;
+    *(float4*)(dstA + i * 256 + lane * 4) = oa;
+    *(float4*)(dstB + i * 256 + lane * 4) = ob;
+    if (dbA) {
+      *(uint2*)(dbA + i * 256 + lane * 4) = make_uint2(pk2(oa.x, oa.y), pk2(oa.z, oa.w));
+      *(uint2*)(dbB + i * 256 + lane * 4) = make_uint2(pk2(ob.x, ob.y), pk2(ob.z, ob.w));
+    }
+  }
+}
+
 struct ScanIn {
   float kk[16][64], wr[16][64], w[16][64], kt[16][64], kka[16][64], v[16][64], g[16][64];
   float c[16][4];
@@ -472,28 +520,29 @@
   ScanIn* in = (ScanIn*)smem;
   float(*ybuf)[64] = (float(*)[64])(smem + 2 * sizeof(ScanIn));
   const int tl = tid >> 4, kq = tid & 15, hc = h * 64 + kq * 4;
-  float mu_r[4], mu_k[4], mu_v[4], kkw[4], kaw[4], omk[4], rkw[4], lg[4], lb[4];
-  {
+  float(*cst)[64] = (float(*)[64])(smem + 2 * sizeof(ScanIn) + 16 * 64 * 4);
+  if (tid < 64) {
     const float* mu = p.in[5] + (size_t)l * 1824;
-#pragma unroll
-    for (int e = 0; e < 4; e++) {
-      mu_r[e] = mu[hc + e];
-      mu_k[e] = mu[512 + hc + e];
-      mu_v[e] = mu[1024 + hc + e];
-      kkw[e] = p.in[11][l * 512 + hc + e];
-      kaw[e] = p.in[12][l * 512 + hc + e];
-      omk[e] = 1.0f - kaw[e];
-      rkw[e] = p.in[13][l * 512 + hc + e];
-      lg[e] = p.in[14][l * 512 + hc + e];
-      lb[e] = p.in[15][l * 512 + hc + e];
-    }
-  }
+    const int ch = h * 64 + tid;
+    cst[0][tid] = mu[ch];
+    cst[1][tid] = mu[512 + ch];
+    cst[2][tid] = mu[1024 + ch];
+    cst[3][tid] = p.in[11][l * 512 + ch];
+    float ka_ = p.in[12][l * 512 + ch];
+    cst[4][tid] = ka_;
+    cst[5][tid] = 1.0f - ka_;
+    cst[6][tid] = p.in[13][l * 512 + ch];
+    cst[7][tid] = p.in[14][l * 512 + ch];
+    cst[8][tid] = p.in[15][l * 512 + ch];
+  }
+  __syncthreads();
   const int rp = lane >> 3, ks = lane & 7, row0 = wave * 16 + rp * 2;
-  float S[2][8];
+  typedef float f2s __attribute__((ext_vector_type(2)));
+  f2s S2[2][4];
 #pragma unroll
   for (int i = 0; i < 2; i++)
 #pragma unroll
-    for (int e = 0; e < 8; e++) S[i][e] = 0.f;
+    for (int e = 0; e < 4; e++) S2[i][e] = f2s{0.f, 0.f};
 
   auto stage = [&](const ScanRaw& w, ScanIn& dst) {
     float r[4], k[4], v[4], rq[4], kp[4], vp[4], a[4], g[4];
@@ -501,6 +550,11 @@
     unpack4(w.rp, rq); unpack4(w.kp, kp); unpack4(w.vp, vp);
     unpack4(w.a, a); unpack4(w.g, g);
     float dec[4] = {w.dec.x, w.dec.y, w.dec.z, w.dec.w};
+    float mu_r[4], mu_k[4], mu_v[4], kkw[4], kaw[4], omk[4], rkw[4];
+    *(float4*)mu_r = *(const float4*)&cst[0][kq * 4]; *(float4*)mu_k = *(const float4*)&cst[1][kq * 4];
+    *(float4*)mu_v = *(const float4*)&cst[2][kq * 4]; *(float4*)kkw = *(const float4*)&cst[3][kq * 4];
+    *(float4*)kaw = *(const float4*)&cst[4][kq * 4]; *(float4*)omk = *(const float4*)&cst[5][kq * 4];
+    *(float4*)rkw = *(const float4*)&cst[6][kq * 4];
     float kkr[4], ss = 0.f;
 #pragma unroll
     for (int e = 0; e < 4; e++) {
@@ -546,43 +600,58 @@
     ScanRaw nx;
     const bool have_next = (c + 1 < NCH);
     if (have_next) nx = scan_fetch(P, DEC, AA, GG, rowbase, (c + 1) * 16 + tl, hc);
-#pragma unroll 2
-    for (int s = 0; s < 16; s++) {
-      float kk[8], wr[8], w[8], kt[8], kka[8];
-      *(float4*)&kk[0] = *(const float4*)&cur.kk[s][ks * 8];
-      *(float4*)&kk[4] = *(const float4*)&cur.kk[s][ks * 8 + 4];
-      *(float4*)&wr[0] = *(const float4*)&cur.wr[s][ks * 8];
-      *(float4*)&wr[4] = *(const float4*)&cur.wr[s][ks * 8 + 4];
-      *(float4*)&w[0] = *(const float4*)&cur.w[s][ks * 8];
-      *(float4*)&w[4] = *(const float4*)&cur.w[s][ks * 8 + 4];
-      *(float4*)&kt[0] = *(const float4*)&cur.kt[s][ks * 8];
-      *(float4*)&kt[4] = *(const float4*)&cur.kt[s][ks * 8 + 4];
-      *(float4*)&kka[0] = *(const float4*)&cur.kka[s][ks * 8];
-      *(float4*)&kka[4] = *(const float4*)&cur.kka[s][ks * 8 + 4];
-      float2 vv = *(const float2*)&cur.v[s][row0];
-      float2 cc = *(const float2*)&cur.c[s][0];
-      float vr[2] = {vv.x, vv.y};
-      float d1[2], d2[2];
-#pragma unroll
-      for (int i = 0; i < 2; i++) {
-        float a0 = 0.f, a1 = 0.f, b0 = 0.f, b1 = 0.f;
-#pragma unroll
-        for (int e = 0; e < 8; e += 2) {
-          a0 = fmaf(S[i][e], kk[e], a0);
-          a1 = fmaf(S[i][e + 1], kk[e + 1], a1);
-          b0 = fmaf(S[i][e], wr[e], b0);
-          b1 = fmaf(S[i][e + 1], wr[e + 1], b1);
-        }
-        d1[i] = sum8(a0 + a1);
-        d2[i] = sum8(b0 + b1);
-      }
-#pragma unroll
-      for (int i = 0; i < 2; i++) {
-        float skk = d1[i];
-        float y = d2[i] - skk * cc.x + vr[i] * cc.y;
-        if (ks == 0) ybuf[s][row0 + i] = y;
-#pragma unroll
-        for (int e = 0; e < 8; e++) S[i][e] = fmaf(S[i][e], w[e], fmaf(-skk, kka[e], vr[i] * kt[e]));
+    {
+      typedef float f2 __attribute__((ext_vector_type(2)));
+      struct StepIn { float4 kk0, kk1, wr0, wr1, w0, w1, kt0, kt1, ka0, ka1; float2 vv, cc; };
+      auto ldstep = [&](int s) {
+        StepIn r;
+        r.kk0 = *(const float4*)&cur.kk[s][ks * 8]; r.kk1 = *(const float4*)&cur.kk[s][ks * 8 + 4];
+        r.wr0 = *(const float4*)&cur.wr[s][ks * 8]; r.wr1 = *(const float4*)&cur.wr[s][ks * 8 + 4];
+        r.w0 = *(const float4*)&cur.w[s][ks * 8];   r.w1 = *(const float4*)&cur.w[s][ks * 8 + 4];
+        r.kt0 = *(const float4*)&cur.kt[s][ks * 8]; r.kt1 = *(const float4*)&cur.kt[s][ks * 8 + 4];
+        r.ka0 = *(const float4*)&cur.kka[s][ks * 8]; r.ka1 = *(const float4*)&cur.kka[s][ks * 8 + 4];
+        r.vv = *(const float2*)&cur.v[s][row0];
+        r.cc = *(const float2*)&cur.c[s][0];
+        return r;
+      };
+#pragma unroll 1
+      for (int s4 = 0; s4 < 16; s4 += 4) {
+      float yv[4][2];
+#pragma unroll
+      for (int u = 0; u < 4; u++) {
+        const int s = s4 + u;
+        const StepIn in_ = ldstep(s);
+        const f2 kk[4] = {{in_.kk0.x, in_.kk0.y}, {in_.kk0.z, in_.kk0.w}, {in_.kk1.x, in_.kk1.y}, {in_.kk1.z, in_.kk1.w}};
+        const f2 wr[4] = {{in_.wr0.x, in_.wr0.y}, {in_.wr0.z, in_.wr0.w}, {in_.wr1.x, in_.wr1.y}, {in_.wr1.z, in_.wr1.w}};
+        const f2 w[4] = {{in_.w0.x, in_.w0.y}, {in_.w0.z, in_.w0.w}, {in_.w1.x, in_.w1.y}, {in_.w1.z, in_.w1.w}};
+        const f2 kt[4] = {{in_.kt0.x, in_.kt0.y}, {in_.kt0.z, in_.kt0.w}, {in_.kt1.x, in_.kt1.y}, {in_.kt1.z, in_.kt1.w}};
+        const f2 ka[4] = {{in_.ka0.x, in_.ka0.y}, {in_.ka0.z, in_.ka0.w}, {in_.ka1.x, in_.ka1.y}, {in_.ka1.z, in_.ka1.w}};
+        const float vr[2] = {in_.vv.x, in_.vv.y};
+        float d1[2], d2[2];
+#pragma unroll
+        for (int i = 0; i < 2; i++) {
+          f2 a = S2[i][0] * kk[0] + S2[i][1] * kk[1];
+          f2 a2 = S2[i][2] * kk[2] + S2[i][3] * kk[3];
+          f2 bq = S2[i][0] * wr[0] + S2[i][1] * wr[1];
+          f2 b2 = S2[i][2] * wr[2] + S2[i][3] * wr[3];
+          a += a2; bq += b2;
+          d1[i] = a.x + a.y;
+          d2[i] = bq.x + bq.y;
+        }
+        d1[0] = sum8(d1[0]); d1[1] = sum8(d1[1]); d2[0] = sum8(d2[0]); d2[1] = sum8(d2[1]);
+#pragma unroll
+        for (int i = 0; i < 2; i++) {
+          const float skk = d1[i];
+          yv[u][i] = d2[i] - skk * in_.cc.x + vr[i] * in_.cc.y;
+          const f2 nsk = {-skk, -skk}, vv2 = {vr[i], vr[i]};
+#pragma unroll
+          for (int e = 0; e < 4; e++) S2[i][e] = S2[i][e] * w[e] + (nsk * ka[e] + vv2 * kt[e]);
+        }
+      }
+      if (ks == 0) {
+#pragma unroll
+        for (int u = 0; u < 4; u++) *(float2*)&ybuf[s4 + u][row0] = make_float2(yv[u][0], yv[u][1]);
+      }
       }
     }
     __syncthreads();
@@ -599,7 +668,8 @@
       float4 g4 = *(const float4*)&cur.g[tl][kq * 4];
       float vv[4] = {v4.x, v4.y, v4.z, v4.w};
       float gg[4] = {g4.x, g4.y, g4.z, g4.w};
-      float o[4];
+      float o[4], lg[4], lb[4];
+      *(float4*)lg = *(const float4*)&cst[7][kq * 4]; *(float4*)lb = *(const float4*)&cst[8][kq * 4];
 #pragma unroll
       for (int e = 0; e < 4; e++) o[e] = (y[e] * rstd * lg[e] + lb[e] + c3 * vv[e]) * gg[e];
       size_t row = (size_t)(rowbase + c * 16 + tl);
@@ -735,37 +805,41 @@
       for (int qb = 0; qb < 2; qb++) {
         const int query = q0 + qb * 16 + fr;
         float mx = -1e30f;
+        if (need_mask) {
+#pragma unroll
+          for (int kb = 0; kb < 4; kb++)
+#pragma unroll
+            for (int j = 0; j < 4; j++) {
+              int key = kt * 64 + kb * 16 + fq * 4 + j;
+              if (key > query) s[kb][qb][j] = -1e30f;
+            }
+        }
 #pragma unroll
         for (int kb = 0; kb < 4; kb++)
-#pragma unroll
-          for (int j = 0; j < 4; j++) {
-            float v = s[kb][qb][j] * sc;
-            if (need_mask) {
-              int key = kt * 64 + kb * 16 + fq * 4 + j;
-              if (key > query) v = -1e30f;
-            }
-            s[kb][qb][j] = v;
-            mx = fmaxf(mx, v);
-          }
+          mx = fmaxf(mx, fmaxf(fmaxf(s[kb][qb][0], s[kb][qb][1]), fmaxf(s[kb][qb][2], s[kb][qb][3])));
         mx = fmaxf(mx, shx(mx, lane, 16));
         mx = fmaxf(mx, shx(mx, lane, 32));
-        float mnew = fmaxf(mrun[qb], mx);
-        float alpha = exp2f(mrun[qb] - mnew);
+        const float mold = mrun[qb];
+        const float mnew = fmaxf(mold, mx * sc);
         mrun[qb] = mnew;
         float ps = 0.f;
 #pragma unroll
         for (int kb = 0; kb < 4; kb++) {
-          float p0 = exp2f(s[kb][qb][0] - mnew), p1 = exp2f(s[kb][qb][1] - mnew);
-          float p2 = exp2f(s[kb][qb][2] - mnew), p3 = exp2f(s[kb][qb][3] - mnew);
+          float p0 = __builtin_amdgcn_exp2f(fmaf(s[kb][qb][0], sc, -mnew)), p1 = __builtin_amdgcn_exp2f(fmaf(s[kb][qb][1], sc, -mnew));
+          float p2 = __builtin_amdgcn_exp2f(fmaf(s[kb][qb][2], sc, -mnew)), p3 = __builtin_amdgcn_exp2f(fmaf(s[kb][qb][3], sc, -mnew));
           ps += (p0 + p1) + (p2 + p3);
           pfw[qb][kb >> 1][(kb & 1) * 2 + 0] = pk2(p0, p1);
           pfw[qb][kb >> 1][(kb & 1) * 2 + 1] = pk2(p2, p3);
         }
-        lrun[qb] = lrun[qb] * alpha + ps;
-#pragma unroll
-        for (int dvb = 0; dvb < 4; dvb++) {
-          O[dvb][qb][0] *= alpha; O[dvb][qb][1] *= alpha; O[dvb][qb][2] *= alpha; O[dvb][qb][3] *= alpha;
-        }
+        if (__builtin_amdgcn_ballot_w64(mnew != mold) != 0) {
+          const float alpha = __builtin_amdgcn_exp2f(mold - mnew);
+          lrun[qb] *= alpha;
+#pragma unroll
+          for (int dvb = 0; dvb < 4; dvb++) {
+            O[dvb][qb][0] *= alpha; O[dvb][qb][1] *= alpha; O[dvb][qb][2] *= alpha; O[dvb][qb][3] *= alpha;
+          }
+        }
+        lrun[qb] += ps;
       }
 #pragma unroll
       for (int s2 = 0; s2 < 2; s2++)
@@ -943,14 +1017,10 @@
       for (int mi = 0; mi < 8; mi++)
 #pragma unroll
         for (int ni = 0; ni < 4; ni++) {
-          int col = nt * 128 + wc * 64 + ni * 16 + fr;
-          if (col < PC_) {
-#pragma unroll
-            for (int j = 0; j < 4; j++) {
-              int row = mt * 256 + wr * 128 + mi * 16 + fq * 4 + j;
-              P[(size_t)row * PC_ + col] = f2bf(acc[mi][ni][j]);
-            }
-          }
+          int col = nt * 128 + wc * 64 + ni * 16 + fq * 4;
+          int row = mt * 256 + wr * 128 + mi * 16 + fr;
+          if (col < PC_)
+            *(uint2*)(P + (size_t)row * PC_ + col) = make_uint2(pk2(acc[mi][ni][0], acc[mi][ni][1]), pk2(acc[mi][ni][2], acc[mi][ni][3]));
         }
     }
     }
@@ -1056,12 +1126,9 @@
         for (int mi = 0; mi < 8; mi++)
 #pragma unroll
           for (int ni = 0; ni < 4; ni++) {
-            int col = sub * 128 + wc * 64 + ni * 16 + fr;
-#pragma unroll
-            for (int j = 0; j < 4; j++) {
-              int row = mt * 256 + wr * 128 + mi * 16 + fq * 4 + j;
-              Q[(size_t)row * 768 + col] = f2bf(acc[mi][ni][j]);
-            }
+            int col = sub * 128 + wc * 64 + ni * 16 + fq * 4;
+            int row = mt * 256 + wr * 128 + mi * 16 + fr;
+            *(uint2*)(Q + (size_t)row * 768 + col) = make_uint2(pk2(acc[mi][ni][0], acc[mi][ni][1]), pk2(acc[mi][ni][2], acc[mi][ni][3]));
           }
       } else if (sub < 10) {
         int nt = sub - 6;
@@ -1071,17 +1138,14 @@
         for (int mi = 0; mi < 8; mi++)
 #pragma unroll
           for (int ni = 0; ni < 4; ni++) {
-            int col = nt * 128 + wc * 64 + ni * 16 + fr;
-#pragma unroll
-            for (int j = 0; j < 4; j++) {
-              int row = mt * 256 + wr * 128 + mi * 16 + fq * 4 + j;
-              KN[(size_t)row * 512 + col] = f2bf(acc[mi][ni][j]);
-            }
+            int col = nt * 128 + wc * 64 + ni * 16 + fq * 4;
+            int row = mt * 256 + wr * 128 + mi * 16 + fr;
+            *(uint2*)(KN + (size_t)row * 512 + col) = make_uint2(pk2(acc[mi][ni][0], acc[mi][ni][1]), pk2(acc[mi][ni][2], acc[mi][ni][3]));
           }
       } else {
         int nt = sub - 10;
         ADma al{P + PKV_, PC_, mt * 256, 0, ZERO, 0};
-        gemm3(acc, al, WL + W_UV, 256, nt * 128, 256, smem, tid);
+        gemm3<4, false>(acc, al, WL + W_UV, 256, nt * 128, 256, smem, tid);
 #pragma unroll
         for (int mi = 0; mi < 8; mi++)
 #pragma unroll
@@ -1106,11 +1170,12 @@
         int u = s_unit;
         __syncthreads();
         if (u >= total) break;
-        if (u < 16) scan_unit(p, l, xcd * 16 + u, smem, tid);
+        const int tidu = launder(tid);
+        if (u < 16) scan_unit(p, l, xcd * 16 + u, smem, tidu);
         else {
           int v = u - 16;
           int g = v / 66, w = v - g * 66;
-          attn_unit(p, xcd * 16 + g * 2 + (w & 1), 32 - (w >> 1), smem, tid);
+          attn_unit(p, xcd * 16 + g * 2 + (w & 1), 32 - (w >> 1), smem, tidu);
         }
         __syncthreads();
       }
@@ -1145,12 +1210,10 @@
       for (int mi = 0; mi < 8; mi++)
 #pragma unroll
         for (int ni = 0; ni < 2; ni++) {
-          int col = nt * 64 + wc * 32 + ni * 16 + fr;
-          int row = mt * 256 + wr * 128 + mi * 16 + fq * 4;
-          MIX[(size_t)(row + 0) * 1024 + col] = f2bf(bflo(sg[mi][ni][0]) * acc[mi][ni][0]);
-          MIX[(size_t)(row + 1) * 1024 + col] = f2bf(bfhi(sg[mi][ni][0]) * acc[mi][ni][1]);
-          MIX[(size_t)(row + 2) * 1024 + col] = f2bf(bflo(sg[mi][ni][1]) * acc[mi][ni][2]);
-          MIX[(size_t)(row + 3) * 1024 + col] = f2bf(bfhi(sg[mi][ni][1]) * acc[mi][ni][3]);
+          int col = nt * 64 + wc * 32 + ni * 16 + fq * 4;
+          int row = mt * 256 + wr * 128 + mi * 16 + fr;
+          *(uint2*)(MIX + (size_t)row * 1024 + col) = make_uint2(pk2(bflo(sg[mi][ni][0]) * acc[mi][ni][0], bfhi(sg[mi][ni][0]) * acc[mi][ni][1]),
+                                                                 pk2(bflo(sg[mi][ni][1]) * acc[mi][ni][2], bfhi(sg[mi][ni][1]) * acc[mi][ni][3]));
         }
       }
       zero_acc8(acc);
@@ -1174,16 +1237,14 @@
       for (int mi = 0; mi < 8; mi++)
 #pragma unroll
         for (int ni = 0; ni < 2; ni++) {
-          int col = nt * 64 + wc * 32 + ni * 16 + fr;
-          int row = mt * 256 + wr * 128 + mi * 16 + fq * 4;
-          float o0 = bf2f(MIX[(size_t)(row + 0) * 1024 + col]) + bflo(sg[mi][ni][0]) * acc[mi][ni][0];
-          float o1 = bf2f(MIX[(size_t)(row + 1) * 1024 + col]) + bfhi(sg[mi][ni][0]) * acc[mi][ni][1];
-          float o2 = bf2f(MIX[(size_t)(row + 2) * 1024 + col]) + bflo(sg[mi][ni][1]) * acc[mi][ni][2];
-          float o3 = bf2f(MIX[(size_t)(row + 3) * 1024 + col]) + bfhi(sg[mi][ni][1]) * acc[mi][ni][3];
-          MIX[(size_t)(row + 0) * 1024 + col] = f2bf(o0);
-          MIX[(size_t)(row + 1) * 1024 + col] = f2bf(o1);
-          MIX[(size_t)(row + 2) * 1024 + col] = f2bf(o2);
-          MIX[(size_t)(row + 3) * 1024 + col] = f2bf(o3);
+          int col = nt * 64 + wc * 32 + ni * 16 + fq * 4;
+          int row = mt * 256 + wr * 128 + mi * 16 + fr;
+          uint2 pm = *(const uint2*)(MIX + (size_t)row * 1024 + col);
+          float o0 = bflo(pm.x) + bflo(sg[mi][ni][0]) * acc[mi][ni][0];
+          float o1 = bfhi(pm.x) + bfhi(sg[mi][ni][0]) * acc[mi][ni][1];
+          float o2 = bflo(pm.y) + bflo(sg[mi][ni][1]) * acc[mi][ni][2];
+          float o3 = bfhi(pm.y) + bfhi(sg[mi][ni][1]) * acc[mi][ni][3];
+          *(uint2*)(MIX + (size_t)row * 1024 + col) = make_uint2(pk2(o0, o1), pk2(o2, o3));
         }
       }
     }
@@ -1203,27 +1264,51 @@
       for (int mi = 0; mi < 8; mi++)
 #pragma unroll
         for (int ni = 0; ni < 4; ni++) {
-          int col = nt * 128 + wc * 64 + ni * 16 + fr;
-#pragma unroll
-          for (int j = 0; j < 4; j++) {
-            int row = mt * 256 + wr * 128 + mi * 16 + fq * 4 + j;
-            float* hp = H + (size_t)row * 1024 + col;
-            float* dp = (prb_ == 0) ? (p.out + (size_t)(row & 65535) * 1024 + col) : hp;
-            *dp = ALPHA_ * (*hp) + acc[mi][ni][j];
-          }
+          int col = nt * 128 + wc * 64 + ni * 16 + fq * 4;
+          int row = mt * 256 + wr * 128 + mi * 16 + fr;
+          float* hp = H + (size_t)row * 1024 + col;
+          float* dp = (prb_ == 0) ? (p.out + (size_t)(row & 65535) * 1024 + col) : hp;
+          float4 hv = *(const float4*)hp;
+          hv.x = ALPHA_ * hv.x + acc[mi][ni][0];
+          hv.y = ALPHA_ * hv.y + acc[mi][ni][1];
+          hv.z = ALPHA_ * hv.z + acc[mi][ni][2];
+          hv.w = ALPHA_ * hv.w + acc[mi][ni][3];
+          *(float4*)dp = hv;
         }
     }
     }
     if (kph == 6) {
     PHASE_TID
-    for (int row = blockIdx.x * 4 + wave; row < M_; row += nblk * 4)
-      ln_row(H + (size_t)row * 1024, p.in[24] + l * 1024, p.in[25] + l * 1024, H + (size_t)row * 1024, lane, HBH + (size_t)row * 1024);
+    for (int row = (blockIdx.x * 4 + wave) * 2; row < M_; row += nblk * 8)
+      ln_row2(H + (size_t)row * 1024, H + (size_t)(row + 1) * 1024, p.in[24] + l * 1024, p.in[25] + l * 1024, H + (size_t)row * 1024, H + (size_t)(row + 1) * 1024, lane, HBH + (size_t)row * 1024, HBH + (size_t)(row + 1) * 1024);
     }
     if (kph == 7) {
     PHASE_TID
     {
       const float* cw = p.in[27] + (size_t)l * 3 * 5632;
       const float* cb = p.in[28] + (size_t)l * 5632;
+#if PROBE_HOT
+      for (int it_ = 0; it_ * nblk < 272 * 44; it_++) {
+        int rest, nt;
+        if (!map_tile(it_, nblk, 272, 44, rest, nt)) continue;
+        f32x4 acc[8][4];
+        zero_acc8(acc);
+#if PROBE_HOT == 1
+        ADma al{HBH, 1024, 0, 0, ZERO, 1, p.ws};
+        gemm3(acc, al, WL + W_UP, 1024, 0, 1024, smem, tid);
+#else
+        int it = rest % 17, b = rest / 17;
+        ADma al{HBH, 1024, b * T_, 254 * it - 2, ZERO, 1, p.ws};
+        gemm3(acc, al, WL + W_UP, 1024, nt * 128, 1024, smem, tid);
+#endif
+        float sacc = 0.f;
+#pragma unroll
+        for (int mi = 0; mi < 8; mi++)
+#pragma unroll
+          for (int ni = 0; ni < 4; ni++) sacc += acc[mi][ni][0] + acc[mi][ni][1] + acc[mi][ni][2] + acc[mi][ni][3];
+        if (sacc == 12345.678f) ACT[tid] = 0;
+      }
+#endif
       for (int it_ = 0; it_ * nblk < 272 * 44; it_++) {
         int rest, nt;
         if (!map_tile(it_, nblk, 272, 44, rest, nt)) continue;
@@ -1232,7 +1317,7 @@
         f32x4 acc[8][4];
         zero_acc8(acc);
         ADma al{HBH, 1024, b * T_, t0, ZERO, 1, p.ws};
-        gemm3(acc, al, WL + W_UP, 1024, nt * 128, 1024, smem, tid);
+        gemm3(acc, al, WL + W_UP, 1024, nt * 128, 1024, smem, launder(tid));
         ACC_COORDS
         float(*ut)[132] = (float(*)[132])smem;
         const int tidh = launder(tid);
@@ -1251,8 +1336,7 @@
             for (int mi = 0; mi < 8; mi++)
 #pragma unroll
               for (int ni = 0; ni < 4; ni++)
-#pragma unroll
-                for (int j = 0; j < 4; j++) ut[half * 2 + mi * 16 + fq * 4 + j][wc * 64 + ni * 16 + fr] = acc[mi][ni][j];
+                *(float4*)&ut[half * 2 + mi * 16 + fr][wc * 64 + ni * 16 + fq * 4] = make_float4(acc[mi][ni][0], acc[mi][ni][1], acc[mi][ni][2], acc[mi][ni][3]);
           }
           __syncthreads();
           const int nq = half ? 130 : 128;
@@ -1290,27 +1374,33 @@
       for (int mi = 0; mi < 8; mi++)
 #pragma unroll
         for (int ni = 0; ni < 4; ni++) {
-          int col = nt * 128 + wc * 64 + ni * 16 + fr;
-#pragma unroll
-          for (int j = 0; j < 4; j++) {
-            int row = mt * 256 + wr * 128 + mi * 16 + fq * 4 + j;
-            float* hp = H + (size_t)row * 1024 + col;
-            float* dp = (prb_ == 0) ? (p.out + (size_t)(row & 65535) * 1024 + col) : hp;
-            *dp = ALPHA_ * (*hp) + acc[mi][ni][j];
-          }
+          int col = nt * 128 + wc * 64 + ni * 16 + fq * 4;
+          int row = mt * 256 + wr * 128 + mi * 16 + fr;
+          float* hp = H + (size_t)row * 1024 + col;
+          float* dp = (prb_ == 0) ? (p.out + (size_t)(row & 65535) * 1024 + col) : hp;
+          float4 hv = *(const float4*)hp;
+          hv.x = ALPHA_ * hv.x + acc[mi][ni][0];
+          hv.y = ALPHA_ * hv.y + acc[mi][ni][1];
+          hv.z = ALPHA_ * hv.z + acc[mi][ni][2];
+          hv.w = ALPHA_ * hv.w + acc[mi][ni][3];
+          *(float4*)dp = hv;
         }
     }
     }
     if (kph == 9) {
     PHASE_TID
     if (l == 0) {
-      for (int row = blockIdx.x * 4 + wave; row < M_; row += nblk * 4)
-        ln_row(H + (size_t)row * 1024, p.in[30], p.in[31], H + (size_t)row * 1024, lane, (row < HB_SPLIT) ? HB1 + (size_t)row * 1024 : HB2 + (size_t)(row - HB_SPLIT) * 1024);
+      for (int row = (blockIdx.x * 4 + wave) * 2; row < M_; row += nblk * 8) {
+        u16* hb = (row < HB_SPLIT) ? HB1 + (size_t)row * 1024 : HB2 + (size_t)(row - HB_SPLIT) * 1024;
+        ln_row2(H + (size_t)row * 1024, H + (size_t)(row + 1) * 1024, p.in[30], p.in[31], H + (size_t)row * 1024, H + (size_t)(row + 1) * 1024, lane, hb, hb + 1024);
+      }
     } else {
-      for (int row = blockIdx.x * 4 + wave; row < M_; row += nblk * 4) {
+      for (int row = (blockIdx.x * 4 + wave) * 2; row < M_; row += nblk * 8) {
         int b = row / T_, t = row % T_;
-        if (t >= NMETA_)
-          ln_row(H + (size_t)row * 1024, p.in[30] + 1024, p.in[31] + 1024, p.out + ((size_t)b * SEQ_ + (t - NMETA_)) * 1024, lane);
+        if (t >= NMETA_) {
+          float* o = p.out + ((size_t)b * SEQ_ + (t - NMETA_)) * 1024;
+          ln_row2(H + (size_t)row * 1024, H + (size_t)(row + 1) * 1024, p.in[30] + 1024, p.in[31] + 1024, o, o + 1024, lane, nullptr, nullptr);
+        }
       }
     }
     }
```

Result: faster. 12.12 ms (-5.0%).
